# Kernel tuning notes

Measured on AMD Instinct MI355X. Metric: run time of the kernel, lower is better.

Reference implementation:

```python
import math
import jax, jax.numpy as jnp
from jax import lax
import numpy as np

D_MODEL = 2048
BATCH = 4
SEQ = 2048
DEPTH = 2

CHUNK = 64
EPS = 1e-6
NEG_INF = -1e30

S5_WIDTH = D_MODEL // 4
S5_GROUP = 16
S5_GROUPS = S5_WIDTH // S5_GROUP
S5_STATE = 64

SSD_WIDTH = D_MODEL // 2
SSD_HEAD_DIM = 64
SSD_HEADS = SSD_WIDTH // SSD_HEAD_DIM
SSD_STATE = 128
SSD_GROUPS = 4
SSD_CONV = 4
SSD_CONV_DIM = SSD_WIDTH + 2 * SSD_GROUPS * SSD_STATE

ATT_WIDTH = D_MODEL // 4
ATT_HEAD_DIM = 64
ATT_HEADS = ATT_WIDTH // ATT_HEAD_DIM
IDX_HEADS = 8
IDX_DIM = 64
TOPK = 256
Q_BLOCK = 128
N_BUCKETS = 32
MAX_DISTANCE = 128
ATT_SCALE = ATT_HEAD_DIM ** -0.5
IDX_W_SCALE = (IDX_HEADS * IDX_DIM) ** -0.5

D_MIX = S5_WIDTH + SSD_WIDTH + ATT_WIDTH
IN_SPLITS = (S5_WIDTH, S5_WIDTH,
             SSD_WIDTH, SSD_CONV_DIM, SSD_HEADS,
             ATT_WIDTH, ATT_HEAD_DIM, ATT_HEAD_DIM,
             IDX_HEADS * IDX_DIM, IDX_DIM, IDX_HEADS,
             ATT_WIDTH)
D_IN = sum(IN_SPLITS)


def rmsnorm(x, w):
    xf = x.astype(jnp.float32)
    y = xf * lax.rsqrt(jnp.mean(xf * xf, axis=-1, keepdims=True) + EPS)
    return (y * w.astype(jnp.float32)).astype(x.dtype)


def s5_combine(e1, e2):
    a1r, a1i, b1r, b1i = e1
    a2r, a2i, b2r, b2i = e2
    ar = a2r * a1r - a2i * a1i
    ai = a2r * a1i + a2i * a1r
    br = a2r * b1r - a2i * b1i + b2r
    bi = a2r * b1i + a2i * b1r + b2i
    return ar, ai, br, bi


def s5_mixer(u, A_re, A_im, log_dt, B_re, B_im, C_re, C_im, D, glu_w, glu_b):
    b, L, _ = u.shape
    ug = u.reshape(b, L, S5_GROUPS, S5_GROUP)
    dt = jnp.exp(log_dt)[:, None]
    lre = jnp.minimum(A_re, -1e-4)
    lim = A_im
    mag = jnp.exp(lre * dt)
    lbr = mag * jnp.cos(lim * dt)
    lbi = mag * jnp.sin(lim * dt)
    nr, ni = lbr - 1.0, lbi
    den = lre * lre + lim * lim
    fr = (nr * lre + ni * lim) / den
    fi = (ni * lre - nr * lim) / den
    bbr = fr[..., None] * B_re - fi[..., None] * B_im
    bbi = fr[..., None] * B_im + fi[..., None] * B_re
    bu_r = jnp.einsum('blgc,gpc->blgp', ug, bbr)
    bu_i = jnp.einsum('blgc,gpc->blgp', ug, bbi)
    a_r = jnp.broadcast_to(lbr[None, None], bu_r.shape)
    a_i = jnp.broadcast_to(lbi[None, None], bu_i.shape)
    _, _, xr, xi = lax.associative_scan(s5_combine, (a_r, a_i, bu_r, bu_i), axis=1)
    y = (jnp.einsum('blgp,gcp->blgc', xr, C_re) - jnp.einsum('blgp,gcp->blgc', xi, C_im)
         + D * ug)
    y = jax.nn.gelu(y.reshape(b, L, S5_WIDTH))
    return y * jax.nn.sigmoid(jnp.einsum('ble,ef->blf', y, glu_w) + glu_b)


def causal_depthwise_conv(x, w, bias):
    k = w.shape[0]
    out = lax.conv_general_dilated(x, w[:, None, :], window_strides=(1,), padding=[(k - 1, 0)],
                                   dimension_numbers=('NWC', 'WIO', 'NWC'),
                                   feature_group_count=x.shape[-1])
    return out + bias


def segsum(a):
    t = a.shape[-1]
    ar = jnp.broadcast_to(a[..., :, None], a.shape + (t,))
    strict = jnp.tril(jnp.ones((t, t), dtype=bool), -1)
    ss = jnp.cumsum(jnp.where(strict, ar, 0), axis=-2)
    return jnp.where(jnp.tril(jnp.ones((t, t), dtype=bool)), ss, -jnp.inf)


def ssd_chunked(xd, a, Bm, Cm):
    b, L, h, p = xd.shape
    n = Bm.shape[-1]
    nc = L // CHUNK
    xc = xd.reshape(b, nc, CHUNK, h, p)
    Bc = Bm.reshape(b, nc, CHUNK, h, n)
    Cc = Cm.reshape(b, nc, CHUNK, h, n)
    ac = jnp.moveaxis(a.reshape(b, nc, CHUNK, h), 3, 1)
    a_cs = jnp.cumsum(ac, axis=-1)
    scores = jnp.einsum('bclhn,bcshn->bhcls', Cc, Bc) * jnp.exp(segsum(ac))
    y_diag = jnp.einsum('bhcls,bcshp->bclhp', scores, xc)
    decay_to_end = jnp.exp(a_cs[..., -1:] - a_cs)
    chunk_states = jnp.einsum('bclhn,bhcl,bclhp->bchpn', Bc, decay_to_end, xc)
    chunk_decay = jnp.exp(a_cs[..., -1])

    def carry_state(state, inp):
        st, dec = inp
        return (state * dec[..., None, None] + st).astype(state.dtype), state

    init = jnp.zeros((b, h, p, n), xd.dtype)
    _, prev = lax.scan(carry_state, init,
                       (jnp.moveaxis(chunk_states, 1, 0), jnp.moveaxis(chunk_decay, 2, 0)))
    prev = jnp.moveaxis(prev, 0, 1)
    y_off = jnp.einsum('bclhn,bchpn,bhcl->bclhp', Cc, prev, jnp.exp(a_cs))
    return (y_diag + y_off).reshape(b, L, h, p)


def ssd_mixer(z, xbc, dt_raw, conv_w, conv_b, dt_bias, A_log, D, norm_w):
    b, L, _ = z.shape
    xbc = jax.nn.silu(causal_depthwise_conv(xbc, conv_w, conv_b))
    xs, Bm, Cm = jnp.split(xbc, [SSD_WIDTH, SSD_WIDTH + SSD_GROUPS * SSD_STATE], axis=-1)
    xs = xs.reshape(b, L, SSD_HEADS, SSD_HEAD_DIM)
    rep = SSD_HEADS // SSD_GROUPS
    Bm = jnp.repeat(Bm.reshape(b, L, SSD_GROUPS, SSD_STATE), rep, axis=2)
    Cm = jnp.repeat(Cm.reshape(b, L, SSD_GROUPS, SSD_STATE), rep, axis=2)
    dt = jax.nn.softplus(dt_raw + dt_bias)
    a = dt * (-jnp.exp(A_log))
    y = ssd_chunked(xs * dt[..., None], a, Bm, Cm) + xs * D[:, None]
    y = y.reshape(b, L, SSD_WIDTH)
    return rmsnorm(y * jax.nn.silu(z), norm_w)


def t5_bucket(rel):
    nb = N_BUCKETS // 2
    max_exact = nb // 2
    ret = jnp.where(rel > 0, nb, 0)
    n = jnp.abs(rel)
    nf = jnp.maximum(n, 1).astype(jnp.float32)
    large = max_exact + (jnp.log(nf / max_exact) / math.log(MAX_DISTANCE / max_exact)
                         * (nb - max_exact)).astype(jnp.int32)
    large = jnp.minimum(large, nb - 1)
    return ret + jnp.where(n < max_exact, n, large)


def gather_rows(src, idx):
    return jax.vmap(lambda s, i: s[i])(src, idx)


def dsa_attention(q, k, v, qi, ki, wi, rel_bias):
    b, L, h, dh = q.shape
    n_sel = min(TOPK, L // 4)
    nblk = L // Q_BLOCK
    key_chunk = jnp.arange(L) // CHUNK

    def to_blocks(arr):
        return jnp.moveaxis(arr.reshape((b, nblk, Q_BLOCK) + arr.shape[2:]), 1, 0)

    def one_block(args):
        qb, qib, wb, blk = args
        t = blk * Q_BLOCK + jnp.arange(Q_BLOCK)
        qc = t // CHUNK
        idx_logits = jnp.einsum('bqhd,bsd->bqhs', qib, ki).astype(jnp.float32)
        score = jnp.einsum('bqhs,bqh->bqs', jax.nn.relu(idx_logits), wb.astype(jnp.float32))
        admissible = key_chunk[None, :] <= qc[:, None]
        score = jnp.where(admissible[None], score, NEG_INF)
        _, sel = lax.top_k(score, n_sel)
        valid = (sel // CHUNK) <= qc[None, :, None]
        k_sel = gather_rows(k, sel)
        v_sel = gather_rows(v, sel)
        logits = jnp.einsum('bqhd,bqkd->bqhk', qb, k_sel).astype(jnp.float32) * ATT_SCALE
        bias = rel_bias[t5_bucket(sel - t[None, :, None])]
        logits = logits + jnp.moveaxis(bias, -1, 2).astype(jnp.float32)
        logits = jnp.where(valid[:, :, None, :], logits, NEG_INF)
        p = jax.nn.softmax(logits, axis=-1).astype(v.dtype)
        return jnp.einsum('bqhk,bqkd->bqhd', p, v_sel)

    out = lax.map(one_block, (to_blocks(q), to_blocks(qi), to_blocks(wi * IDX_W_SCALE),
                              jnp.arange(nblk)))
    return jnp.moveaxis(out, 0, 1).reshape(b, L, h * dh)


def setup_inputs(seed: int = 0) -> dict:
    key = jax.random.key(seed)
    ks = jax.random.split(key, 24)
    f32 = jnp.float32

    def nrm(k, shape, s):
        return s * jax.random.normal(k, shape, f32)

    x = jax.random.normal(ks[0], (BATCH, SEQ, D_MODEL), f32)
    norm_w = 1.0 + nrm(ks[1], (DEPTH, D_MODEL), 0.02)
    w_in = nrm(ks[2], (DEPTH, D_MODEL, D_IN), D_MODEL ** -0.5)
    n_idx = jnp.arange(S5_STATE, dtype=f32)
    s5_A_re = -0.5 + nrm(ks[3], (DEPTH, S5_GROUPS, S5_STATE), 0.01)
    s5_A_im = math.pi * n_idx + nrm(ks[4], (DEPTH, S5_GROUPS, S5_STATE), 0.01)
    s5_log_dt = jax.random.uniform(ks[5], (DEPTH, S5_GROUPS), f32, math.log(1e-3), math.log(1e-1))
    s5_B_re = nrm(ks[6], (DEPTH, S5_GROUPS, S5_STATE, S5_GROUP), (2 * S5_GROUP) ** -0.5)
    s5_B_im = nrm(ks[7], (DEPTH, S5_GROUPS, S5_STATE, S5_GROUP), (2 * S5_GROUP) ** -0.5)
    s5_C_re = nrm(ks[8], (DEPTH, S5_GROUPS, S5_GROUP, S5_STATE), S5_STATE ** -0.5)
    s5_C_im = nrm(ks[9], (DEPTH, S5_GROUPS, S5_GROUP, S5_STATE), S5_STATE ** -0.5)
    s5_D = nrm(ks[10], (DEPTH, S5_GROUPS, S5_GROUP), 0.5)
    s5_glu_w = nrm(ks[11], (DEPTH, S5_WIDTH, S5_WIDTH), S5_WIDTH ** -0.5)
    s5_glu_b = nrm(ks[12], (DEPTH, S5_WIDTH), 0.01)
    ssd_conv_w = nrm(ks[13], (DEPTH, SSD_CONV, SSD_CONV_DIM), SSD_CONV ** -0.5)
    ssd_conv_b = nrm(ks[14], (DEPTH, SSD_CONV_DIM), 0.01)
    dt0 = jnp.exp(jax.random.uniform(ks[15], (DEPTH, SSD_HEADS), f32, math.log(1e-3), math.log(1e-1)))
    ssd_dt_bias = dt0 + jnp.log(-jnp.expm1(-dt0))
    ssd_A_log = jnp.log(jax.random.uniform(ks[16], (DEPTH, SSD_HEADS), f32, 1.0, 16.0))
    ssd_D = 1.0 + nrm(ks[17], (DEPTH, SSD_HEADS), 0.1)
    ssd_norm_w = 1.0 + nrm(ks[18], (DEPTH, SSD_WIDTH), 0.02)
    rel_bias = nrm(ks[19], (N_BUCKETS, ATT_HEADS), 0.5)
    w_out = nrm(ks[20], (DEPTH, D_MIX, D_MODEL), D_MIX ** -0.5)
    final_norm_w = 1.0 + nrm(ks[21], (D_MODEL,), 0.02)
    return {'x': x, 'norm_w': norm_w, 'w_in': w_in,
            's5_A_re': s5_A_re, 's5_A_im': s5_A_im, 's5_log_dt': s5_log_dt,
            's5_B_re': s5_B_re, 's5_B_im': s5_B_im, 's5_C_re': s5_C_re, 's5_C_im': s5_C_im,
            's5_D': s5_D, 's5_glu_w': s5_glu_w, 's5_glu_b': s5_glu_b,
            'ssd_conv_w': ssd_conv_w, 'ssd_conv_b': ssd_conv_b, 'ssd_dt_bias': ssd_dt_bias,
            'ssd_A_log': ssd_A_log, 'ssd_D': ssd_D, 'ssd_norm_w': ssd_norm_w,
            'rel_bias': rel_bias, 'w_out': w_out, 'final_norm_w': final_norm_w}


def reference(x, norm_w, w_in, s5_A_re, s5_A_im, s5_log_dt, s5_B_re, s5_B_im, s5_C_re, s5_C_im,
              s5_D, s5_glu_w, s5_glu_b, ssd_conv_w, ssd_conv_b, ssd_dt_bias, ssd_A_log, ssd_D,
              ssd_norm_w, rel_bias, w_out, final_norm_w):
    b, L, _ = x.shape
    offsets = [int(o) for o in np.cumsum(IN_SPLITS)[:-1]]
    for l in range(DEPTH):
        h = rmsnorm(x, norm_w[l])
        proj = jnp.einsum('bld,de->ble', h, w_in[l])
        (s5_u, s5_z, ssd_z, ssd_xbc, ssd_dt, att_q, att_k, att_v,
         idx_q, idx_k, idx_w, att_z) = jnp.split(proj, offsets, axis=-1)
        y_s5 = s5_mixer(s5_u, s5_A_re[l], s5_A_im[l], s5_log_dt[l], s5_B_re[l], s5_B_im[l],
                        s5_C_re[l], s5_C_im[l], s5_D[l], s5_glu_w[l], s5_glu_b[l]) * jax.nn.silu(s5_z)
        y_ssd = ssd_mixer(ssd_z, ssd_xbc, ssd_dt, ssd_conv_w[l], ssd_conv_b[l], ssd_dt_bias[l],
                          ssd_A_log[l], ssd_D[l], ssd_norm_w[l])
        y_att = dsa_attention(att_q.reshape(b, L, ATT_HEADS, ATT_HEAD_DIM), att_k, att_v,
                              idx_q.reshape(b, L, IDX_HEADS, IDX_DIM), idx_k, idx_w,
                              rel_bias) * jax.nn.silu(att_z)
        mix = jnp.concatenate([y_s5, y_ssd, y_att], axis=-1)
        x = x + jnp.einsum('ble,ed->bld', mix, w_out[l])
    return rmsnorm(x, final_norm_w)
```

## Files before the change

### kernel.hip

```cpp
#include <hip/hip_runtime.h>
#include <cstdint>
#include <cstdio>
#include <hip/hip_cooperative_groups.h>
namespace cg = cooperative_groups;

__device__ __forceinline__ int otid() { int t = threadIdx.x; asm volatile("" : "+v"(t)); return t; }
__device__ __forceinline__ int obid() { int b = blockIdx.x; asm volatile("" : "+s"(b)); return b; }
namespace pg8 {
#define PG8_LAS __attribute__((address_space(3)))
typedef unsigned short bf16_t;
typedef short bf16x8 __attribute__((ext_vector_type(8)));
typedef float f32x4 __attribute__((ext_vector_type(4)));
typedef unsigned u32x4 __attribute__((ext_vector_type(4)));
constexpr int BM = 256, BK = 64, HALF = 128, HTB = HALF * BK * 2  , STAGE_BYTES = 8 * HTB, NXCD = 8, WGM = 8;

__host__ __device__ __forceinline__ int lds_byte(int r, int c) { const int st = (r >> 4) * 2 + (c >> 5), rr = r & 15, cc = c & 31, ob = rr * 64 + cc * 2; return st * 1024 + (ob ^ (((ob >> 9) & 1) << 5)); }
__host__ __device__ __forceinline__ void stage_rc(int b, int& R, int& C) { const int st = b / 1024, sb = b % 1024, swz = sb ^ (((sb >> 9) & 1) << 5); R = (st >> 1) * 16 + swz / 64; C = (st & 1) * 32 + (swz % 64) / 2; }
__host__ __device__ __forceinline__ int perm32(int rho) { const int n = rho >> 4, i = rho & 15; return 8 * (i >> 2) + 4 * n + (i & 3); }

struct Unit { int pm, pn; };
struct Gemm { const bf16_t* A; const bf16_t* Bt; int M, N, K; };

struct StaticOrder {
    int nM, nN, nwg, G, c;
    __host__ __device__ void init(int M, int N, int G_, int c_) { nM = M / BM; nN = N / BM; nwg = nM * nN; G = G_; c = c_; }
    __host__ __device__ bool next(int i, Unit& u) const {
        const long L = (long)i * G + c; if (L >= nwg) return false;
        int wgid = (int)L; { const int q = nwg / NXCD, r = nwg % NXCD, xcd = wgid % NXCD, off = wgid / NXCD; wgid = (xcd < r ? xcd * (q + 1) : r * (q + 1) + (xcd - r) * q) + off; }
        const int nig = WGM * nN, gid = wgid / nig, fm = gid * WGM, gsz = (nM - fm) < WGM ? (nM - fm) : WGM;
        u.pm = fm + ((wgid % nig) % gsz); u.pn = (wgid % nig) / gsz; return true;
    }
    __device__ __forceinline__ void a_ready(const Unit&) const {}
    __device__ __forceinline__ void done(const Unit&) const {}
};


__device__ __forceinline__ unsigned cvt_pk_bf16(float lo, float hi) { unsigned r; asm volatile("v_cvt_pk_bf16_f32 %0, %1, %2" : "=v"(r) : "v"(lo), "v"(hi)); return r; }
template <class Epi, class Sched, bool ALIGN_EPI = false, bool SP2 = false>
__device__ __forceinline__ void gemm_phase(PG8_LAS unsigned char* lds, const Gemm g, const Sched& S, const Epi& E) {
    const int tid = otid(), wid = __builtin_amdgcn_readfirstlane(tid >> 6), lane = tid & 63, wr = wid >> 2, wc = wid & 3, fr = lane & 15, fq = lane >> 4;
    const int K = g.K, nt = K / BK;
    unsigned voffA[2], voffB[2];
#pragma unroll
    for (int i = 0; i < 2; ++i) { int R, C; stage_rc(tid * 16 + i * 8192, R, C); const int Rb = Epi::PERM ? ((R & ~31) + perm32(R & 31)) : R;
        voffA[i] = (unsigned)(R * K + C) * 2u; voffB[i] = (unsigned)(Rb * K + C) * 2u; }
    const size_t kstep = (size_t)(BK * 2);
    const size_t hstep = (size_t)HALF * K * 2;
    const size_t tstep = 2 * hstep;
    const unsigned ldsw = (unsigned)wid * 1024u;
    const int aoff = lds_byte(wr * 64 + fr, fq * 8), boff = lds_byte(wc * 32 + fr, fq * 8);
#define PG8_SA(b, h) (((b) * 2 + (h)) * HTB)
#define PG8_SB(b, h) ((4 + (b) * 2 + (h)) * HTB)
#define PG8_STAGE(bufoff, gbase, voff) do { _Pragma("unroll") for (int _i = 0; _i < 2; ++_i) \
        __builtin_amdgcn_global_load_lds((const unsigned*)((const char*)(gbase) + (voff)[_i]), (PG8_LAS unsigned*)(lds + (bufoff) + ldsw + _i * 8192), 16, 0, 0); } while (0)
#define PG8_LDA(dst, b, h) do { _Pragma("unroll") for (int m = 0; m < 4; ++m) _Pragma("unroll") for (int k = 0; k < 2; ++k) dst[m][k] = *(const PG8_LAS bf16x8*)(lds + PG8_SA(b, h) + aoff + m * 2048 + k * 1024); } while (0)
#define PG8_LDB(dst, b, h) do { _Pragma("unroll") for (int n = 0; n < 2; ++n) _Pragma("unroll") for (int k = 0; k < 2; ++k) dst[n][k] = *(const PG8_LAS bf16x8*)(lds + PG8_SB(b, h) + boff + n * 2048 + k * 1024); } while (0)
#define PG8_MMA(ai, bj, At, Bt) do { __builtin_amdgcn_s_setprio(1); _Pragma("unroll") for (int m = 0; m < 4; ++m) _Pragma("unroll") for (int n = 0; n < 2; ++n) _Pragma("unroll") for (int k = 0; k < 2; ++k) \
        acc[ai][bj][m][n] = __builtin_amdgcn_mfma_f32_16x16x32_bf16(Bt[n][k], At[m][k], acc[ai][bj][m][n], 0, 0, 0); __builtin_amdgcn_s_setprio(0); } while (0)
#define PG8_WAIT_V(n) asm volatile("s_waitcnt vmcnt(" #n ")" ::: "memory")
#define PG8_WAIT_L(n) asm volatile("s_waitcnt lgkmcnt(" #n ")" ::: "memory")
#define PG8_BAR __builtin_amdgcn_s_barrier()
#define PG8_SCHED __builtin_amdgcn_sched_barrier(0)
    Unit cur, nxt; int ui = 0;
    if (!S.next(0, cur)) return;
    f32x4 acc[2][2][4][2];
#pragma unroll
    for (int a = 0; a < 2; ++a)
#pragma unroll
        for (int b = 0; b < 2; ++b)
#pragma unroll
            for (int m = 0; m < 4; ++m)
#pragma unroll
                for (int n = 0; n < 2; ++n) acc[a][b][m][n] = (f32x4){0.f, 0.f, 0.f, 0.f};
    bf16x8 At[4][2], B0[2][2], B1[2][2];
    const char* cA = (const char*)g.A + (size_t)cur.pm * tstep; const char* cB = (const char*)g.Bt + (size_t)cur.pn * tstep;
    S.a_ready(cur);
    if constexpr (SP2) {
        PG8_STAGE(PG8_SB(0, 0), cB, voffB); PG8_STAGE(PG8_SB(0, 1), cB + hstep, voffB); PG8_STAGE(PG8_SA(0, 0), cA, voffA); PG8_STAGE(PG8_SA(0, 1), cA + hstep, voffA);
        if (wr == 1) PG8_BAR;
        PG8_WAIT_V(2); PG8_BAR;
        PG8_STAGE(PG8_SB(1, 0), cB + kstep, voffB); PG8_STAGE(PG8_SA(1, 0), cA + kstep, voffA); PG8_STAGE(PG8_SB(1, 1), cB + hstep + kstep, voffB);
        PG8_WAIT_V(6); PG8_BAR;
    } else {
        PG8_STAGE(PG8_SB(0, 0), cB, voffB); PG8_STAGE(PG8_SA(0, 0), cA, voffA); PG8_STAGE(PG8_SB(0, 1), cB + hstep, voffB); PG8_STAGE(PG8_SA(0, 1), cA + hstep, voffA);
        if (wr == 1) PG8_BAR;
        PG8_WAIT_V(4); PG8_BAR;
        PG8_STAGE(PG8_SB(1, 0), cB + kstep, voffB); PG8_STAGE(PG8_SA(1, 0), cA + kstep, voffA); PG8_STAGE(PG8_SB(1, 1), cB + hstep + kstep, voffB);
        PG8_WAIT_V(6); PG8_BAR;
    }
    for (;;) {
        const bool has_next = S.next(ui + 1, nxt);
        const char* nA = has_next ? (const char*)g.A + (size_t)nxt.pm * tstep : cA; const char* nB = has_next ? (const char*)g.Bt + (size_t)nxt.pn * tstep : cB;
        for (int t = 0; t < nt; t += 2) {
            const bool last = (t == nt - 2);
            const char* a1 = cA + (size_t)(t + 1) * kstep;
            const char* a2 = last ? nA : cA + (size_t)(t + 2) * kstep; const char* b2 = last ? nB : cB + (size_t)(t + 2) * kstep;
            const char* a3 = a2 + kstep; const char* b3 = b2 + kstep;
            if (last && has_next) S.a_ready(nxt);
            if constexpr (SP2) {
            PG8_LDB(B0, 0, 0); PG8_LDB(B1, 0, 1); PG8_SCHED; PG8_LDA(At, 0, 0); PG8_STAGE(PG8_SA(1, 1), a1 + hstep, voffA);
            PG8_WAIT_V(8); PG8_WAIT_L(0); PG8_BAR; PG8_MMA(0, 0, At, B0); PG8_MMA(0, 1, At, B1); PG8_BAR; PG8_SCHED;
            PG8_LDA(At, 0, 1); PG8_STAGE(PG8_SB(0, 0), b2, voffB); PG8_STAGE(PG8_SB(0, 1), b2 + hstep, voffB); PG8_STAGE(PG8_SA(0, 0), a2, voffA);
            PG8_WAIT_V(8); PG8_WAIT_L(0); PG8_BAR; PG8_MMA(1, 0, At, B0); PG8_MMA(1, 1, At, B1); PG8_BAR; PG8_SCHED;
            PG8_LDB(B0, 1, 0); PG8_LDB(B1, 1, 1); PG8_SCHED; PG8_LDA(At, 1, 0); PG8_STAGE(PG8_SA(0, 1), a2 + hstep, voffA);
            PG8_WAIT_V(8); PG8_WAIT_L(0); PG8_BAR; PG8_MMA(0, 0, At, B0); PG8_MMA(0, 1, At, B1); PG8_BAR; PG8_SCHED;
            PG8_LDA(At, 1, 1); PG8_STAGE(PG8_SB(1, 0), b3, voffB); PG8_STAGE(PG8_SB(1, 1), b3 + hstep, voffB); PG8_STAGE(PG8_SA(1, 0), a3, voffA);
            PG8_WAIT_V(8); PG8_WAIT_L(0); PG8_BAR; PG8_MMA(1, 0, At, B0); PG8_MMA(1, 1, At, B1); PG8_BAR; PG8_SCHED;
            } else {
            PG8_LDB(B0, 0, 0); PG8_SCHED; PG8_LDA(At, 0, 0); PG8_STAGE(PG8_SA(1, 1), a1 + hstep, voffA);
            PG8_WAIT_L(8); PG8_BAR; PG8_WAIT_L(0); PG8_MMA(0, 0, At, B0); PG8_BAR; PG8_SCHED;
            PG8_LDB(B1, 0, 1); PG8_STAGE(PG8_SB(0, 0), b2, voffB);
            PG8_BAR; PG8_WAIT_L(0); PG8_MMA(0, 1, At, B1); PG8_BAR;
            PG8_LDA(At, 0, 1); PG8_STAGE(PG8_SA(0, 0), a2, voffA);
            PG8_BAR; PG8_WAIT_L(0); PG8_MMA(1, 0, At, B0); PG8_BAR; PG8_SCHED;
            PG8_STAGE(PG8_SB(0, 1), b2 + hstep, voffB);
            PG8_WAIT_V(6); PG8_BAR; PG8_MMA(1, 1, At, B1); PG8_BAR;
            PG8_LDB(B0, 1, 0); PG8_SCHED; PG8_LDA(At, 1, 0); PG8_STAGE(PG8_SA(0, 1), a2 + hstep, voffA);
            PG8_WAIT_L(8); PG8_BAR; PG8_WAIT_L(0); PG8_MMA(0, 0, At, B0); PG8_BAR; PG8_SCHED;
            PG8_LDB(B1, 1, 1); PG8_STAGE(PG8_SB(1, 0), b3, voffB);
            PG8_BAR; PG8_WAIT_L(0); PG8_MMA(0, 1, At, B1); PG8_BAR;
            PG8_LDA(At, 1, 1); PG8_STAGE(PG8_SA(1, 0), a3, voffA);
            PG8_BAR; PG8_WAIT_L(0); PG8_MMA(1, 0, At, B0); PG8_BAR; PG8_SCHED;
            PG8_STAGE(PG8_SB(1, 1), b3 + hstep, voffB);
            PG8_WAIT_V(6); PG8_BAR; PG8_MMA(1, 1, At, B1); PG8_BAR;
            }
        }
        if constexpr (ALIGN_EPI) { if (wr == 0) PG8_BAR; }
        if constexpr (!Epi::AFTER_DRAIN) { E(acc, cur, wr, wc, fr, fq); S.done(cur); }
        if (!has_next) break;
#pragma unroll
        for (int a = 0; a < 2; ++a)
#pragma unroll
            for (int b = 0; b < 2; ++b)
#pragma unroll
                for (int m = 0; m < 4; ++m)
#pragma unroll
                    for (int n = 0; n < 2; ++n) acc[a][b][m][n] = (f32x4){0.f, 0.f, 0.f, 0.f};
        cur = nxt; cA = nA; cB = nB; ++ui;
        if constexpr (ALIGN_EPI) { if (wr == 1) PG8_BAR; }
    }
    PG8_WAIT_V(0);
    if constexpr (!ALIGN_EPI) { if (wr == 0) PG8_BAR; }
    PG8_BAR;
    if constexpr (Epi::AFTER_DRAIN) { E.fused(acc, cur, wr, wc, fr, fq, lds, wid, lane); S.done(cur); }
#undef PG8_SA
#undef PG8_SB
#undef PG8_STAGE
#undef PG8_LDA
#undef PG8_LDB
#undef PG8_MMA
#undef PG8_WAIT_V
#undef PG8_WAIT_L
#undef PG8_BAR
#undef PG8_SCHED
}
}

constexpr int D_MODEL = 2048, BATCH = 4, SEQ = 2048, DEPTH = 2;
constexpr int M_TOK = BATCH * SEQ;
constexpr int D_IN = 5848;
constexpr float EPS = 1e-6f;
constexpr int PP = 5888;
constexpr int P_S5U = 0, P_S5Z = 512, P_SSDZ = 1024, P_XBC = 2048, P_AQ = 4096, P_IQ = 4608, P_AZ = 5120, P_AK = 5632, P_AV = 5696, P_IK = 5760, P_DT = 5824, P_IW = 5840;
constexpr int MX_S5 = 0, MX_SSD = 512, MX_ATT = 1536;

typedef unsigned short bf16;
typedef unsigned u32x4 __attribute__((ext_vector_type(4)));
typedef unsigned u32x2 __attribute__((ext_vector_type(2)));
typedef float f32x4 __attribute__((ext_vector_type(4)));
#define LAS __attribute__((address_space(3)))

constexpr size_t MiB = 1u << 20;
constexpr size_t WS_CTL = 0;
constexpr size_t WS_WIN = 2 * MiB;
constexpr size_t WIN_L = (size_t)PP * 2048 * 2;
constexpr size_t WS_WOUT = 48 * MiB;
constexpr size_t WOUT_L = (size_t)2048 * 2048 * 2;
constexpr size_t WS_WGLU = 64 * MiB;
constexpr size_t WGLU_L = (size_t)512 * 512 * 2;
constexpr size_t WS_S5P = 65 * MiB;
constexpr size_t WS_SIDE = 66 * MiB;
constexpr size_t WS_XB = 68 * MiB;
constexpr size_t WS_PROJ = 100 * MiB;
constexpr size_t WS_MIX = 192 * MiB;
constexpr size_t WS_YG = 224 * MiB;
constexpr size_t WS_DTS = 67 * MiB;
constexpr size_t WS_CS = WS_DTS + 512 * 1024;
constexpr size_t WS_XC = 232 * MiB;
constexpr size_t WS_XT1 = 264 * MiB;
constexpr size_t WS_XT2 = 280 * MiB;
constexpr size_t WS_BTR = 296 * MiB;
constexpr size_t WS_CST = 304 * MiB;
constexpr size_t WS_SSQ = 336 * MiB;
constexpr size_t WS_BTAB = 336 * MiB + 512 * 1024;
constexpr size_t WS_VF = 337 * MiB;
constexpr size_t WS_KF = 338 * MiB;
constexpr size_t WS_IKF = 339 * MiB;
constexpr size_t WS_END = 340 * MiB;
static_assert(WS_WIN + 2 * WIN_L <= WS_WOUT && WS_WOUT + 2 * WOUT_L <= WS_WGLU, "ws map");

struct Args {
    const float* in[22];
    float* out;
    unsigned char* ws;
};

__device__ __forceinline__ float bf2f(unsigned v) { return __uint_as_float(v << 16); }
__device__ __forceinline__ unsigned f2bf(float f) { unsigned u = __float_as_uint(f); return (u + 0x7fffu + ((u >> 16) & 1u)) >> 16; }
__device__ __forceinline__ unsigned pk2(float lo, float hi) { return f2bf(lo) | (f2bf(hi) << 16); }
__device__ __forceinline__ float4 ldbf4(const bf16* p) { const u32x2 u = *(const u32x2*)p; float4 r; r.x = __uint_as_float(u.x << 16); r.y = __uint_as_float(u.x & 0xffff0000u); r.z = __uint_as_float(u.y << 16); r.w = __uint_as_float(u.y & 0xffff0000u); return r; }
__device__ __forceinline__ void unpack8(const u32x4 u, float* f) {
    f[0] = __uint_as_float(u.x << 16); f[1] = __uint_as_float(u.x & 0xffff0000u); f[2] = __uint_as_float(u.y << 16); f[3] = __uint_as_float(u.y & 0xffff0000u);
    f[4] = __uint_as_float(u.z << 16); f[5] = __uint_as_float(u.z & 0xffff0000u); f[6] = __uint_as_float(u.w << 16); f[7] = __uint_as_float(u.w & 0xffff0000u);
}

__device__ __forceinline__ float wave_sum(float v) {
#pragma unroll
    for (int o = 1; o < 64; o <<= 1) v += __shfl_xor(v, o);
    return v;
}
__device__ __forceinline__ float wave_max(float v) {
#pragma unroll
    for (int o = 1; o < 64; o <<= 1) v = fmaxf(v, __shfl_xor(v, o));
    return v;
}
__device__ __forceinline__ float siluf(float x) { return x / (1.0f + expf(-x)); }
__device__ __forceinline__ float sigmoidf_(float x) { return 1.0f / (1.0f + expf(-x)); }
__device__ __forceinline__ float gelu_tanh(float x) { return 0.5f * x * (1.0f + tanhf(0.7978845608028654f * (x + 0.044715f * x * x * x))); }
__device__ __forceinline__ float softplusf_(float x) { return fmaxf(x, 0.f) + log1pf(expf(-fabsf(x))); }

struct EpiProj {
    static constexpr bool PERM = true, AFTER_DRAIN = false;
    bf16* P; float* side; bf16* VF; bf16* KF; bf16* IKF;
    __device__ __forceinline__ void operator()(const pg8::f32x4 (&acc)[2][2][4][2], const pg8::Unit& u, int wr, int wc, int fr, int fq) const {
        const int row0 = u.pm * 256 + wr * 64 + fr, col0 = u.pn * 256 + wc * 32 + 8 * fq;
        const bool last = (u.pn == 22);
        const bool sidew = last && (wc == 2) && (fq < 3);
#pragma unroll
        for (int ai = 0; ai < 2; ++ai)
#pragma unroll
            for (int m = 0; m < 4; ++m) {
                const int row = row0 + ai * 128 + m * 16;
                bf16* rowp = P + (size_t)row * PP + col0;
                const int bb = row >> 11, t = row & 2047;
#pragma unroll
                for (int bj = 0; bj < 2; ++bj) {
                    const pg8::f32x4 v0 = acc[ai][bj][m][0], v1 = acc[ai][bj][m][1];
                    u32x4 w; w.x = pg8::cvt_pk_bf16(v0[0], v0[1]); w.y = pg8::cvt_pk_bf16(v0[2], v0[3]); w.z = pg8::cvt_pk_bf16(v1[0], v1[1]); w.w = pg8::cvt_pk_bf16(v1[2], v1[3]);
                    *(u32x4*)(rowp + bj * 128) = w;
                    if (last) {
                        if (bj == 1 && sidew) { float* sp = side + (size_t)row * 32 + 8 * fq; *(pg8::f32x4*)sp = v0; *(pg8::f32x4*)(sp + 4) = v1; }
                        if (wc < 2) {
                            if (bj == 0) *(u32x4*)(KF + ((((size_t)(bb * 64 + (t >> 5)) * 2 + ((t >> 4) & 1)) * 2 + wc) * 64 + fq * 16 + (t & 15)) * 8) = w;
                            else *(u32x4*)(IKF + (((size_t)(bb * 128 + (t >> 4)) * 2 + wc) * 64 + fq * 16 + (t & 15)) * 8) = w;
                        } else if (bj == 0) {
                            const int kk32 = t & 31;
                            bf16* vp = VF + ((((size_t)(bb * 64 + (t >> 5)) * 4 + (wc - 2) * 2 + (fq >> 1)) * 64 + ((kk32 & 15) >> 2) * 16 + 8 * (fq & 1)) * 8) + (kk32 >> 4) * 4 + (kk32 & 3);
#pragma unroll
                            for (int e = 0; e < 4; ++e) { vp[e * 8] = (bf16)f2bf(v0[e]); vp[(4 + e) * 8] = (bf16)f2bf(v1[e]); }
                        }
                    }
                }
            }
    }
};
struct EpiOut {
    static constexpr bool PERM = false, AFTER_DRAIN = false;
    const float* base; float* out;
    __device__ __forceinline__ void operator()(const pg8::f32x4 (&acc)[2][2][4][2], const pg8::Unit& u, int wr, int wc, int fr, int fq) const {
        const int col0 = u.pn * 256 + wc * 32 + 4 * fq;
#pragma unroll
        for (int ai = 0; ai < 2; ++ai)
#pragma unroll
            for (int m = 0; m < 4; ++m) {
                const int r = u.pm * 256 + ai * 128 + wr * 64 + m * 16 + fr; const size_t off = (size_t)r * D_MODEL + col0;
#pragma unroll
                for (int bj = 0; bj < 2; ++bj)
#pragma unroll
                    for (int n = 0; n < 2; ++n) { const pg8::f32x4 bs = *(const pg8::f32x4*)(base + off + bj * 128 + n * 16); *(pg8::f32x4*)(out + off + bj * 128 + n * 16) = bs + acc[ai][bj][m][n]; }
            }
    }
};
struct EpiGlu {
    static constexpr bool PERM = true, AFTER_DRAIN = false;
    const bf16* yg; const bf16* proj; const float* gb; bf16* mix;
    __device__ __forceinline__ void operator()(const pg8::f32x4 (&acc)[2][2][4][2], const pg8::Unit& u, int wr, int wc, int fr, int fq) const {
        const int row0 = u.pm * 256 + wr * 64 + fr, col0 = u.pn * 256 + wc * 32 + 8 * fq;
#pragma unroll
        for (int ai = 0; ai < 2; ++ai)
#pragma unroll
            for (int m = 0; m < 4; ++m) {
                const int row = row0 + ai * 128 + m * 16;
#pragma unroll
                for (int bj = 0; bj < 2; ++bj) {
                    const int c = col0 + bj * 128;
                    float y[8], z[8], o[8];
                    unpack8(*(const u32x4*)(yg + (size_t)row * 512 + c), y);
                    unpack8(*(const u32x4*)(proj + (size_t)row * PP + P_S5Z + c), z);
                    const pg8::f32x4 b0 = *(const pg8::f32x4*)(gb + c), b1 = *(const pg8::f32x4*)(gb + c + 4);
                    const pg8::f32x4 v0 = acc[ai][bj][m][0] + b0, v1 = acc[ai][bj][m][1] + b1;
#pragma unroll
                    for (int j = 0; j < 4; ++j) { o[j] = y[j] * sigmoidf_(v0[j]) * siluf(z[j]); o[4 + j] = y[4 + j] * sigmoidf_(v1[j]) * siluf(z[4 + j]); }
                    u32x4 w; w.x = pk2(o[0], o[1]); w.y = pk2(o[2], o[3]); w.z = pk2(o[4], o[5]); w.w = pk2(o[6], o[7]);
                    *(u32x4*)(mix + (size_t)row * D_MODEL + MX_S5 + c) = w;
                }
            }
    }
};

__device__ __forceinline__ int win_src_col(int n) {
    if (n < 4096) return n;
    if (n < 4608) return n - 4096 + 4112;
    if (n < 5120) return n - 4608 + 4752;
    if (n < 5632) return n - 5120 + 5336;
    if (n < 5696) return n - 5632 + 4624;
    if (n < 5760) return n - 5696 + 4688;
    if (n < 5824) return n - 5760 + 5264;
    if (n < 5840) return n - 5824 + 4096;
    if (n < 5848) return n - 5840 + 5328;
    return -1;
}
template <int MODE>
__device__ __forceinline__ void transpose_item(const float* W, int K, int Nsrc, bf16* WT, float* scr, int kb, int nb, int lane) {
    const int k0 = 64 * kb, n0 = 32 * nb;
    const int nsrc = (MODE == 1) ? win_src_col(n0 + (lane & 31)) : (n0 + (lane & 31));
#pragma unroll 8
    for (int i = 0; i < 32; ++i) { const int kk = 2 * i + (lane >> 5); scr[kk * 33 + (lane & 31)] = (nsrc >= 0) ? W[(size_t)(k0 + kk) * Nsrc + nsrc] : 0.f; }
    asm volatile("s_waitcnt lgkmcnt(0)" ::: "memory");
    const int c = lane & 7;
#pragma unroll
    for (int j = 0; j < 4; ++j) { const int n = (lane >> 3) + 8 * j; const float* s = scr + (8 * c) * 33 + n;
        u32x4 o; o.x = pk2(s[0 * 33], s[1 * 33]); o.y = pk2(s[2 * 33], s[3 * 33]); o.z = pk2(s[4 * 33], s[5 * 33]); o.w = pk2(s[6 * 33], s[7 * 33]);
        *(u32x4*)(WT + (size_t)(n0 + n) * K + k0 + 8 * c) = o; }
    asm volatile("s_waitcnt lgkmcnt(0)" ::: "memory");
}

constexpr size_t S5P_LAM = 0, S5P_BBT = 64 * 1024, S5P_CT = 64 * 1024 + 256 * 1024;
__device__ __forceinline__ void phase_s5_params(const Args& a) {
    float* lam = (float*)(a.ws + WS_S5P + S5P_LAM);
    bf16* BBT = (bf16*)(a.ws + WS_S5P + S5P_BBT);
    bf16* CT = (bf16*)(a.ws + WS_S5P + S5P_CT);
    const int gt = obid() * 512 + otid();
    if (gt >= 2 * 32 * 64) return;
    const int l = gt / 2048, g = (gt / 64) % 32, p = gt % 64;
    const float A_re = a.in[3][gt], A_im = a.in[4][gt];
    const float dt = expf(a.in[5][l * 32 + g]);
    const float lre = fminf(A_re, -1e-4f), lim = A_im;
    const float mag = expf(lre * dt);
    const float lbr = mag * cosf(lim * dt), lbi = mag * sinf(lim * dt);
    const float nr = lbr - 1.0f, ni = lbi;
    const float den = lre * lre + lim * lim;
    const float fr = (nr * lre + ni * lim) / den, fi = (ni * lre - nr * lim) / den;
    lam[gt * 2] = lbr; lam[gt * 2 + 1] = lbi;
    for (int c = 0; c < 16; ++c) {
        const float Bre = a.in[6][gt * 16 + c], Bim = a.in[7][gt * 16 + c];
        BBT[((size_t)(l * 32 + g) * 128 + p) * 16 + c] = (bf16)f2bf(fr * Bre - fi * Bim);
        BBT[((size_t)(l * 32 + g) * 128 + 64 + p) * 16 + c] = (bf16)f2bf(fr * Bim + fi * Bre);
        CT[((size_t)(l * 32 + g) * 16 + c) * 128 + p] = (bf16)f2bf(a.in[8][((size_t)(l * 32 + g) * 16 + c) * 64 + p]);
        CT[((size_t)(l * 32 + g) * 16 + c) * 128 + 64 + p] = (bf16)f2bf(-a.in[9][((size_t)(l * 32 + g) * 16 + c) * 64 + p]);
    }
}

__device__ __forceinline__ void phase_rmsnorm_bf16(const float* X, const float* w, bf16* XB) {
    const int wave = otid() >> 6, lane = otid() & 63;
    const int nw = blockDim.x >> 6;
    for (int row = obid() * nw + wave; row < M_TOK; row += gridDim.x * nw) {
        const float4* xr = (const float4*)(X + (size_t)row * D_MODEL);
        float4 v[8]; float s = 0.f;
#pragma unroll
        for (int j = 0; j < 8; ++j) { v[j] = xr[lane + 64 * j]; s += v[j].x * v[j].x + v[j].y * v[j].y + v[j].z * v[j].z + v[j].w * v[j].w; }
        s = wave_sum(s);
        const float rs = 1.0f / sqrtf(s * (1.0f / D_MODEL) + EPS);
        u32x2* hr = (u32x2*)(XB + (size_t)row * D_MODEL);
#pragma unroll
        for (int j = 0; j < 8; ++j) { const float4 ww = ((const float4*)w)[lane + 64 * j];
            u32x2 o; o.x = pk2(v[j].x * rs * ww.x, v[j].y * rs * ww.y); o.y = pk2(v[j].z * rs * ww.z, v[j].w * rs * ww.w); hr[lane + 64 * j] = o; }
    }
}
__device__ __forceinline__ void phase_rmsnorm_f32(const float* X, const float* w, float* H) {
    const int wave = otid() >> 6, lane = otid() & 63;
    const int nw = blockDim.x >> 6;
    for (int row = obid() * nw + wave; row < M_TOK; row += gridDim.x * nw) {
        const float4* xr = (const float4*)(X + (size_t)row * D_MODEL);
        float4 v[8]; float s = 0.f;
#pragma unroll
        for (int j = 0; j < 8; ++j) { v[j] = xr[lane + 64 * j]; s += v[j].x * v[j].x + v[j].y * v[j].y + v[j].z * v[j].z + v[j].w * v[j].w; }
        s = wave_sum(s);
        const float rs = 1.0f / sqrtf(s * (1.0f / D_MODEL) + EPS);
        float4* hr = (float4*)(H + (size_t)row * D_MODEL);
#pragma unroll
        for (int j = 0; j < 8; ++j) { const float4 ww = ((const float4*)w)[lane + 64 * j];
            float4 o; o.x = v[j].x * rs * ww.x; o.y = v[j].y * rs * ww.y; o.z = v[j].z * rs * ww.z; o.w = v[j].w * rs * ww.w; hr[lane + 64 * j] = o; }
    }
}

__device__ __forceinline__ void phase_prologue(const Args& a, float* smem) {
    const int wave = otid() >> 6, lane = otid() & 63;
    float* scr = smem + wave * 4096;
    const int gw = obid() * 8 + wave, NGW = gridDim.x * 8;
    constexpr int I_IN = 32 * (PP / 32), I_OUT = 32 * 64, I_GLU = 8 * 16;
    constexpr int NIT = 2 * (I_IN + I_OUT + I_GLU);
    for (int it = gw; it < NIT; it += NGW) {
        int r = it; const int l = r / (I_IN + I_OUT + I_GLU); r -= l * (I_IN + I_OUT + I_GLU);
        if (r < I_IN) { transpose_item<1>(a.in[2] + (size_t)l * D_MODEL * D_IN, 2048, D_IN, (bf16*)(a.ws + WS_WIN + l * WIN_L), scr, r / (PP / 32), r % (PP / 32), lane); continue; }
        r -= I_IN;
        if (r < I_OUT) { transpose_item<0>(a.in[20] + (size_t)l * D_MODEL * D_MODEL, 2048, 2048, (bf16*)(a.ws + WS_WOUT + l * WOUT_L), scr, r / 64, r % 64, lane); continue; }
        r -= I_OUT;
        transpose_item<0>(a.in[11] + (size_t)l * 512 * 512, 512, 512, (bf16*)(a.ws + WS_WGLU + l * WGLU_L), scr, r / 16, r % 16, lane);
    }
    phase_s5_params(a);
    phase_rmsnorm_bf16(a.in[0], a.in[1], (bf16*)(a.ws + WS_XB));
}

typedef short bf16x8 __attribute__((ext_vector_type(8)));
typedef float f32x16 __attribute__((ext_vector_type(16)));
#define MFMA32(a, b, c) __builtin_amdgcn_mfma_f32_32x32x16_bf16((a), (b), (c), 0, 0, 0)
#define MFMA16(a, b, c) __builtin_amdgcn_mfma_f32_16x16x32_bf16((a), (b), (c), 0, 0, 0)
__device__ __forceinline__ int crow(int r, int hh) { return (r & 3) + 8 * (r >> 2) + 4 * hh; }
__device__ __forceinline__ bf16x8 ld16(const bf16* p) { return *(const bf16x8*)p; }
__device__ __forceinline__ bf16x8 ld8x2(const bf16* p0, const bf16* p1) { const u32x2 x = *(const u32x2*)p0, y = *(const u32x2*)p1; const u32x4 v = {x.x, x.y, y.x, y.y}; return __builtin_bit_cast(bf16x8, v); }
__device__ __forceinline__ f32x16 zero16() { f32x16 z;
#pragma unroll
    for (int i = 0; i < 16; ++i) z[i] = 0.f; return z; }

template <bool OUT>
__device__ __forceinline__ void s5_tile(const bf16* proj, bf16* yg, float* T, size_t row0, int g, int lane, const bf16x8 (&bb)[4], const bf16x8 (&ct)[4], float ar, float ai, float dd, float& xr, float& xi) {
    const int r = lane & 31, hh = lane >> 5, cc = lane & 15, q4 = lane >> 4;
    const bf16x8 uf = ld16(proj + (row0 + r) * PP + P_S5U + g * 16 + 8 * hh);
#pragma unroll
    for (int nb = 0; nb < 4; ++nb) {
        const f32x16 acc = MFMA32(uf, bb[nb], zero16());
#pragma unroll
        for (int rg = 0; rg < 16; ++rg) T[crow(rg, hh) * 132 + nb * 32 + r] = acc[rg];
    }
    asm volatile("s_waitcnt lgkmcnt(0)" ::: "memory");
#pragma unroll 8
    for (int t = 0; t < 32; ++t) {
        const float bur = T[t * 132 + lane], bui = T[t * 132 + 64 + lane];
        const float nxr = fmaf(ar, xr, fmaf(-ai, xi, bur));
        const float nxi = fmaf(ar, xi, fmaf(ai, xr, bui));
        xr = nxr; xi = nxi;
        if (OUT) { T[t * 132 + lane] = xr; T[t * 132 + 64 + lane] = xi; }
    }
    if (OUT) {
        asm volatile("s_waitcnt lgkmcnt(0)" ::: "memory");
#pragma unroll
        for (int mt = 0; mt < 2; ++mt) {
            f32x4 y = {0.f, 0.f, 0.f, 0.f};
#pragma unroll
            for (int kk = 0; kk < 4; ++kk) {
                const float* tp = T + (mt * 16 + cc) * 132 + kk * 32 + 8 * q4;
                const float4 f0 = *(const float4*)tp, f1 = *(const float4*)(tp + 4);
                u32x4 av; av.x = pk2(f0.x, f0.y); av.y = pk2(f0.z, f0.w); av.z = pk2(f1.x, f1.y); av.w = pk2(f1.z, f1.w);
                y = MFMA16(__builtin_bit_cast(bf16x8, av), ct[kk], y);
            }
#pragma unroll
            for (int rg = 0; rg < 4; ++rg) {
                const size_t row = row0 + mt * 16 + q4 * 4 + rg;
                const float ul = bf2f(proj[row * PP + P_S5U + g * 16 + cc]);
                yg[row * 512 + g * 16 + cc] = (bf16)f2bf(gelu_tanh(y[rg] + dd * ul));
            }
        }
    }
    asm volatile("s_waitcnt lgkmcnt(0)" ::: "memory");
}

__device__ __forceinline__ void phase_s5(const Args& a, int l, float* smem) {
    const bf16* proj = (const bf16*)(a.ws + WS_PROJ);
    bf16* yg = (bf16*)(a.ws + WS_YG);
    const float* lam = (const float*)(a.ws + WS_S5P + S5P_LAM) + (size_t)l * 32 * 64 * 2;
    const bf16* BBT = (const bf16*)(a.ws + WS_S5P + S5P_BBT) + (size_t)l * 32 * 128 * 16;
    const bf16* CT = (const bf16*)(a.ws + WS_S5P + S5P_CT) + (size_t)l * 32 * 16 * 128;
    const float* Dp = a.in[10] + (size_t)l * 512;
    const int tid = otid(), wave = tid >> 6, lane = tid & 63, r = lane & 31, hh = lane >> 5, cc = lane & 15, q4 = lane >> 4;
    float* T = smem + wave * 4224;
    float* segend = smem + 8 * 4224;
    for (int unit = obid(); unit < BATCH * 32; unit += gridDim.x) {
        const int b = unit >> 5, g = unit & 31;
        const float ar = lam[(g * 64 + lane) * 2], ai = lam[(g * 64 + lane) * 2 + 1];
        bf16x8 bb[4], ct[4];
#pragma unroll
        for (int nb = 0; nb < 4; ++nb) bb[nb] = ld16(BBT + ((size_t)(g * 128 + nb * 32 + r)) * 16 + 8 * hh);
#pragma unroll
        for (int kk = 0; kk < 4; ++kk) ct[kk] = ld16(CT + ((size_t)(g * 16 + cc)) * 128 + kk * 32 + 8 * q4);
        const float dd = Dp[g * 16 + cc];
        __syncthreads();
        float xr = 0.f, xi = 0.f;
        const size_t rowb = (size_t)b * SEQ + wave * 256;
#pragma unroll 1
        for (int tile = 0; tile < 8; ++tile) s5_tile<false>(proj, yg, T, rowb + tile * 32, g, lane, bb, ct, ar, ai, dd, xr, xi);
        segend[wave * 128 + lane] = xr; segend[wave * 128 + 64 + lane] = xi;
        __syncthreads();
        float pr = ar, pi = ai;
#pragma unroll
        for (int i = 0; i < 8; ++i) { const float t = pr * pr - pi * pi; pi = 2.f * pr * pi; pr = t; }
        float cr = 0.f, ci = 0.f;
        for (int w2 = 0; w2 < wave; ++w2) { const float sr = segend[w2 * 128 + lane], si = segend[w2 * 128 + 64 + lane]; const float t = pr * cr - pi * ci + sr; ci = pr * ci + pi * cr + si; cr = t; }
        xr = cr; xi = ci;
#pragma unroll 1
        for (int tile = 0; tile < 8; ++tile) s5_tile<true>(proj, yg, T, rowb + tile * 32, g, lane, bb, ct, ar, ai, dd, xr, xi);
    }
}


__device__ __forceinline__ void phase_ssd_pre(const Args& a, int l, float* smem) {
    const bf16* proj = (const bf16*)(a.ws + WS_PROJ);
    const float* side = (const float*)(a.ws + WS_SIDE);
    float* DTS = (float*)(a.ws + WS_DTS); float* CS = (float*)(a.ws + WS_CS);
    bf16* XC = (bf16*)(a.ws + WS_XC); bf16* XT1 = (bf16*)(a.ws + WS_XT1); bf16* XT2 = (bf16*)(a.ws + WS_XT2); bf16* BTR = (bf16*)(a.ws + WS_BTR);
    const float* cw = a.in[13] + (size_t)l * 4 * 2048;
    const float* cb = a.in[14] + (size_t)l * 2048;
    float* dtl = smem; float* csl = smem + 1024;
    const int tid = otid(), wave = tid >> 6, lane = tid & 63;
    for (int u = obid(); u < 512; u += gridDim.x) {
        const int b = u >> 7, c = (u >> 2) & 31, q = u & 3;
        const size_t row0 = (size_t)b * SEQ + c * 64;
        __syncthreads();
#pragma unroll
        for (int k = 0; k < 2; ++k) {
            const int h = wave * 2 + k;
            const float dtv = softplusf_(side[(row0 + lane) * 32 + h] + a.in[15][l * 16 + h]);
            float v = dtv * (-expf(a.in[16][l * 16 + h]));
#pragma unroll
            for (int o = 1; o < 64; o <<= 1) { const float t = __shfl_up(v, o); if (lane >= o) v += t; }
            dtl[lane * 16 + h] = dtv; csl[lane * 16 + h] = v;
            if (q == 0) { DTS[(row0 + lane) * 16 + h] = dtv; CS[(row0 + lane) * 16 + h] = v; }
        }
        __syncthreads();
        const int cp = tid & 255, th = tid >> 8, ch = q * 512 + 2 * cp;
        float w0[4], w1[4];
#pragma unroll
        for (int k = 0; k < 4; ++k) { w0[k] = cw[k * 2048 + ch]; w1[k] = cw[k * 2048 + ch + 1]; }
        const float b0 = cb[ch], b1 = cb[ch + 1];
        const bf16* pcol = proj + P_XBC + ch;
        float xa[11], xb[11];
#pragma unroll
        for (int i = 0; i < 3; ++i) {
            const int t = th * 32 - 3 + i;
            unsigned v = 0u; if (c * 64 + t >= 0) v = *(const unsigned*)(pcol + (row0 + t) * PP);
            xa[i] = __uint_as_float(v << 16); xb[i] = __uint_as_float(v & 0xffff0000u);
        }
        const int hx = ch >> 6;
#pragma unroll 1
        for (int grp = 0; grp < 4; ++grp) {
            const int t0 = th * 32 + grp * 8;
#pragma unroll
            for (int i = 0; i < 8; ++i) { const unsigned v = *(const unsigned*)(pcol + (row0 + t0 + i) * PP); xa[3 + i] = __uint_as_float(v << 16); xb[3 + i] = __uint_as_float(v & 0xffff0000u); }
            float ya[8], yb[8];
#pragma unroll
            for (int i = 0; i < 8; ++i) {
                float s0 = b0, s1 = b1;
#pragma unroll
                for (int k = 0; k < 4; ++k) { s0 = fmaf(w0[k], xa[i + k], s0); s1 = fmaf(w1[k], xb[i + k], s1); }
                ya[i] = siluf(s0); yb[i] = siluf(s1);
                *(unsigned*)(XC + (row0 + t0 + i) * 2048 + ch) = pk2(ya[i], yb[i]);
            }
            if (q < 2) {
                bf16* d1 = XT1 + ((size_t)b * 1024 + ch) * 2048 + c * 64 + t0;
                bf16* d2 = XT2 + ((size_t)b * 1024 + ch) * 2048 + c * 64 + t0;
                u32x4 o; o.x = pk2(ya[0], ya[1]); o.y = pk2(ya[2], ya[3]); o.z = pk2(ya[4], ya[5]); o.w = pk2(ya[6], ya[7]); *(u32x4*)d1 = o;
                o.x = pk2(yb[0], yb[1]); o.y = pk2(yb[2], yb[3]); o.z = pk2(yb[4], yb[5]); o.w = pk2(yb[6], yb[7]); *(u32x4*)(d1 + 2048) = o;
                float wg[8]; const float cend = csl[63 * 16 + hx];
#pragma unroll
                for (int i = 0; i < 8; ++i) wg[i] = dtl[(t0 + i) * 16 + hx] * expf(cend - csl[(t0 + i) * 16 + hx]);
                o.x = pk2(ya[0] * wg[0], ya[1] * wg[1]); o.y = pk2(ya[2] * wg[2], ya[3] * wg[3]); o.z = pk2(ya[4] * wg[4], ya[5] * wg[5]); o.w = pk2(ya[6] * wg[6], ya[7] * wg[7]); *(u32x4*)d2 = o;
                o.x = pk2(yb[0] * wg[0], yb[1] * wg[1]); o.y = pk2(yb[2] * wg[2], yb[3] * wg[3]); o.z = pk2(yb[4] * wg[4], yb[5] * wg[5]); o.w = pk2(yb[6] * wg[6], yb[7] * wg[7]); *(u32x4*)(d2 + 2048) = o;
            } else if (q == 2) {
                bf16* d1 = BTR + ((size_t)b * 512 + (ch - 1024)) * 2048 + c * 64 + t0;
                u32x4 o; o.x = pk2(ya[0], ya[1]); o.y = pk2(ya[2], ya[3]); o.z = pk2(ya[4], ya[5]); o.w = pk2(ya[6], ya[7]); *(u32x4*)d1 = o;
                o.x = pk2(yb[0], yb[1]); o.y = pk2(yb[2], yb[3]); o.z = pk2(yb[4], yb[5]); o.w = pk2(yb[6], yb[7]); *(u32x4*)(d1 + 2048) = o;
            }
#pragma unroll
            for (int i = 0; i < 3; ++i) { xa[i] = xa[8 + i]; xb[i] = xb[8 + i]; }
        }
    }
}

__device__ __forceinline__ void phase_ssd1(const Args& a) {
    const bf16* XT2 = (const bf16*)(a.ws + WS_XT2); const bf16* BTR = (const bf16*)(a.ws + WS_BTR); bf16* CST = (bf16*)(a.ws + WS_CST);
    const int tid = otid(), wave = tid >> 6, lane = tid & 63, r = lane & 31, hh = lane >> 5;
    for (int u = obid() * 8 + wave; u < 2048; u += gridDim.x * 8) {
        const int b = u >> 9, c = (u >> 4) & 31, h = u & 15, g = h >> 2;
        bf16x8 af[2][4];
#pragma unroll
        for (int pb = 0; pb < 2; ++pb)
#pragma unroll
            for (int kk = 0; kk < 4; ++kk) af[pb][kk] = ld16(XT2 + ((size_t)b * 1024 + h * 64 + pb * 32 + r) * 2048 + c * 64 + kk * 16 + 8 * hh);
        bf16* outb = CST + ((size_t)((b * 32 + c) * 16 + h)) * 64 * 128;
#pragma unroll 1
        for (int nb = 0; nb < 4; ++nb) {
            bf16x8 bfr[4];
#pragma unroll
            for (int kk = 0; kk < 4; ++kk) bfr[kk] = ld16(BTR + ((size_t)b * 512 + g * 128 + nb * 32 + r) * 2048 + c * 64 + kk * 16 + 8 * hh);
#pragma unroll
            for (int pb = 0; pb < 2; ++pb) {
                f32x16 acc = zero16();
#pragma unroll
                for (int kk = 0; kk < 4; ++kk) acc = MFMA32(af[pb][kk], bfr[kk], acc);
#pragma unroll
                for (int rg = 0; rg < 16; ++rg) outb[(pb * 32 + crow(rg, hh)) * 128 + nb * 32 + r] = (bf16)f2bf(acc[rg]);
            }
        }
    }
}

__device__ __forceinline__ void phase_ssd2(const Args& a) {
    const float* CS = (const float*)(a.ws + WS_CS); bf16* CST = (bf16*)(a.ws + WS_CST);
    for (int e = obid() * 512 + otid(); e < 4 * 16 * 64 * 32; e += gridDim.x * 512) {
        const int b = e >> 15, h = (e >> 11) & 15, pn = e & 2047;
        float st0 = 0.f, st1 = 0.f, st2 = 0.f, st3 = 0.f;
        u32x2* ptr = (u32x2*)(CST + ((size_t)(b * 32 * 16 + h)) * 8192 + (size_t)pn * 4);
        u32x2 nxt = *ptr;
#pragma unroll 1
        for (int c = 0; c < 32; ++c) {
            const u32x2 cur = nxt;
            if (c + 1 < 32) nxt = *(ptr + (size_t)(c + 1) * 16 * 8192 / 4);
            const float dec = expf(CS[((size_t)b * SEQ + c * 64 + 63) * 16 + h]);
            u32x2 o; o.x = pk2(st0, st1); o.y = pk2(st2, st3);
            *(ptr + (size_t)c * 16 * 8192 / 4) = o;
            st0 = fmaf(st0, dec, __uint_as_float(cur.x << 16)); st1 = fmaf(st1, dec, __uint_as_float(cur.x & 0xffff0000u));
            st2 = fmaf(st2, dec, __uint_as_float(cur.y << 16)); st3 = fmaf(st3, dec, __uint_as_float(cur.y & 0xffff0000u));
        }
    }
}

__device__ __forceinline__ void phase_ssd3(const Args& a, int l, float* smem) {
    const bf16* proj = (const bf16*)(a.ws + WS_PROJ);
    const bf16* XC = (const bf16*)(a.ws + WS_XC); const bf16* XT1 = (const bf16*)(a.ws + WS_XT1); const bf16* PREV = (const bf16*)(a.ws + WS_CST);
    const float* DTS = (const float*)(a.ws + WS_DTS); const float* CS = (const float*)(a.ws + WS_CS);
    float* SSQ = (float*)(a.ws + WS_SSQ); bf16* mix = (bf16*)(a.ws + WS_MIX);
    const int tid = otid(), wave = tid >> 6, lane = tid & 63, r = lane & 31, hh = lane >> 5;
    float* ybuf = smem + wave * 4480;
    float* csl = ybuf + 64 * 68; float* dtl = csl + 64;
    for (int u = obid() * 8 + wave; u < 2048; u += gridDim.x * 8) {
        const int b = u >> 9, c = (u >> 4) & 31, h = u & 15, g = h >> 2;
        const size_t row0 = (size_t)b * SEQ + c * 64;
        csl[lane] = CS[(row0 + lane) * 16 + h]; dtl[lane] = DTS[(row0 + lane) * 16 + h];
        asm volatile("s_waitcnt lgkmcnt(0)" ::: "memory");
        const float Dh = a.in[17][l * 16 + h];
        const bf16* prevb = PREV + ((size_t)((b * 32 + c) * 16 + h)) * 64 * 128;
#pragma unroll 1
        for (int lb = 0; lb < 2; ++lb) {
            bf16x8 cf[8];
#pragma unroll
            for (int kk = 0; kk < 8; ++kk) cf[kk] = ld16(XC + (row0 + lb * 32 + r) * 2048 + 1536 + g * 128 + kk * 16 + 8 * hh);
            f32x16 yo[2]; yo[0] = zero16(); yo[1] = zero16();
#pragma unroll
            for (int pb = 0; pb < 2; ++pb)
#pragma unroll
                for (int kk = 0; kk < 8; ++kk) { const bf16x8 pf = ld16(prevb + (pb * 32 + r) * 128 + kk * 16 + 8 * hh); yo[pb] = MFMA32(pf, cf[kk], yo[pb]); }
            const float csL = csl[lb * 32 + r];
            const float eL = expf(csL);
            f32x16 yd[2]; yd[0] = zero16(); yd[1] = zero16();
#pragma unroll 1
            for (int sb = 0; sb <= lb; ++sb) {
                f32x16 gt = zero16();
#pragma unroll
                for (int kk = 0; kk < 8; ++kk) { const bf16x8 bfm = ld16(XC + (row0 + sb * 32 + r) * 2048 + 1024 + g * 128 + kk * 16 + 8 * hh); gt = MFMA32(bfm, cf[kk], gt); }
                const int lcol = lb * 32 + r;
#pragma unroll
                for (int rg = 0; rg < 16; ++rg) { const int sidx = sb * 32 + crow(rg, hh); const float v = gt[rg] * expf(fminf(csL - csl[sidx], 0.f)) * dtl[sidx]; gt[rg] = (sidx <= lcol) ? v : 0.f; }
#pragma unroll
                for (int s16 = 0; s16 < 2; ++s16) {
                    u32x4 sv; sv.x = pk2(gt[8 * s16 + 0], gt[8 * s16 + 1]); sv.y = pk2(gt[8 * s16 + 2], gt[8 * s16 + 3]); sv.z = pk2(gt[8 * s16 + 4], gt[8 * s16 + 5]); sv.w = pk2(gt[8 * s16 + 6], gt[8 * s16 + 7]);
                    const bf16x8 sf = __builtin_bit_cast(bf16x8, sv);
#pragma unroll
                    for (int pb = 0; pb < 2; ++pb) {
                        const bf16* xp = XT1 + ((size_t)b * 1024 + h * 64 + pb * 32 + r) * 2048 + c * 64 + sb * 32 + 16 * s16 + 4 * hh;
                        const bf16x8 xf = ld8x2(xp, xp + 8);
                        yd[pb] = MFMA32(xf, sf, yd[pb]);
                    }
                }
            }
#pragma unroll
            for (int pb = 0; pb < 2; ++pb)
#pragma unroll
                for (int rg = 0; rg < 16; ++rg) ybuf[(lb * 32 + r) * 68 + pb * 32 + crow(rg, hh)] = yd[pb][rg] + eL * yo[pb][rg];
        }
        asm volatile("s_waitcnt lgkmcnt(0)" ::: "memory");
#pragma unroll 1
        for (int it = 0; it < 8; ++it) {
            const int lrow = it * 8 + (lane >> 3), p8 = (lane & 7) * 8;
            const size_t row = row0 + lrow;
            const float4 y0 = *(const float4*)(ybuf + lrow * 68 + p8), y1 = *(const float4*)(ybuf + lrow * 68 + p8 + 4);
            float x8[8], z8[8];
            unpack8(*(const u32x4*)(XC + row * 2048 + h * 64 + p8), x8);
            unpack8(*(const u32x4*)(proj + row * PP + P_SSDZ + h * 64 + p8), z8);
            const float yy[8] = {y0.x, y0.y, y0.z, y0.w, y1.x, y1.y, y1.z, y1.w};
            float o[8]; float ss = 0.f;
#pragma unroll
            for (int j = 0; j < 8; ++j) { o[j] = (yy[j] + Dh * x8[j]) * siluf(z8[j]); ss = fmaf(o[j], o[j], ss); }
            ss += __shfl_xor(ss, 1); ss += __shfl_xor(ss, 2); ss += __shfl_xor(ss, 4);
            if ((lane & 7) == 0) SSQ[row * 16 + h] = ss;
            u32x4 w; w.x = pk2(o[0], o[1]); w.y = pk2(o[2], o[3]); w.z = pk2(o[4], o[5]); w.w = pk2(o[6], o[7]);
            *(u32x4*)(mix + row * D_MODEL + MX_SSD + h * 64 + p8) = w;
        }
        asm volatile("s_waitcnt lgkmcnt(0)" ::: "memory");
    }
}

__device__ __forceinline__ void phase_ssd_norm(const Args& a, int l) {
    const float* SSQ = (const float*)(a.ws + WS_SSQ);
    bf16* mix = (bf16*)(a.ws + WS_MIX);
    const float* nwp = a.in[18] + (size_t)l * 1024;
    const int tid = otid(), wave = tid >> 6, lane = tid & 63;
    for (int row = obid() * 8 + wave; row < M_TOK; row += gridDim.x * 8) {
        float s = (lane < 16) ? SSQ[(size_t)row * 16 + lane] : 0.f;
        s = wave_sum(s);
        const float rs = 1.0f / sqrtf(s * (1.0f / 1024.f) + EPS);
#pragma unroll
        for (int j = 0; j < 2; ++j) {
            bf16* p = mix + (size_t)row * D_MODEL + MX_SSD + (lane + 64 * j) * 8;
            float v[8]; unpack8(*(const u32x4*)p, v);
            const float4 w0 = *(const float4*)(nwp + (lane + 64 * j) * 8), w1 = *(const float4*)(nwp + (lane + 64 * j) * 8 + 4);
            u32x4 o; o.x = pk2(v[0] * rs * w0.x, v[1] * rs * w0.y); o.y = pk2(v[2] * rs * w0.z, v[3] * rs * w0.w); o.z = pk2(v[4] * rs * w1.x, v[5] * rs * w1.y); o.w = pk2(v[6] * rs * w1.z, v[7] * rs * w1.w);
            *(u32x4*)p = o;
        }
    }
}

__device__ __forceinline__ int t5_bucket(int rel) {
    const int ret = rel > 0 ? 16 : 0; const int n = rel < 0 ? -rel : rel;
    if (n < 8) return ret + n;
    const int e = 31 - __clz(n);
    int v = 8 + 2 * (e - 3) + ((n * n) >= (1 << (2 * e + 1)) ? 1 : 0);
    return ret + (v < 15 ? v : 15);
}

__device__ __forceinline__ void phase_btab(const Args& a) {
    float* bt = (float*)(a.ws + WS_BTAB);
    for (int i = obid() * 512 + otid(); i < 8 * 4096; i += gridDim.x * 512) { const int h = i >> 12, rel = (i & 4095) - 2048; bt[i] = a.in[19][t5_bucket(rel) * 8 + h] * 1.4426950408889634f; }
}

typedef float f32x4v __attribute__((ext_vector_type(4)));
constexpr int SC_STRIDE = 2052;
__device__ __forceinline__ unsigned cvtpk(float lo, float hi) { unsigned r; asm("v_cvt_pk_bf16_f32 %0, %1, %2" : "=v"(r) : "v"(lo), "v"(hi)); return r; }
__device__ __forceinline__ float rows_max(float x) {
    auto r = __builtin_amdgcn_permlane32_swap(__float_as_uint(x), __float_as_uint(x), false, false); x = fmaxf(__uint_as_float(r[0]), __uint_as_float(r[1]));
    auto q = __builtin_amdgcn_permlane16_swap(__float_as_uint(x), __float_as_uint(x), false, false); return fmaxf(__uint_as_float(q[0]), __uint_as_float(q[1]));
}
__device__ __forceinline__ float rows_sum(float x) {
    auto r = __builtin_amdgcn_permlane32_swap(__float_as_uint(x), __float_as_uint(x), false, false); x = __uint_as_float(r[0]) + __uint_as_float(r[1]);
    auto q = __builtin_amdgcn_permlane16_swap(__float_as_uint(x), __float_as_uint(x), false, false); return __uint_as_float(q[0]) + __uint_as_float(q[1]);
}
__device__ __forceinline__ int wave_isum(int x) {
    x += __builtin_amdgcn_update_dpp(0, x, 0x111, 0xf, 0xf, true);
    x += __builtin_amdgcn_update_dpp(0, x, 0x112, 0xf, 0xf, true);
    x += __builtin_amdgcn_update_dpp(0, x, 0x114, 0xf, 0xf, true);
    x += __builtin_amdgcn_update_dpp(0, x, 0x118, 0xf, 0xf, true);
    x += __builtin_amdgcn_update_dpp(0, x, 0x142, 0xa, 0xf, false);
    x += __builtin_amdgcn_update_dpp(0, x, 0x143, 0xc, 0xf, false);
    return __builtin_amdgcn_readlane(x, 63);
}
__device__ __forceinline__ unsigned wave_umin(unsigned v) {
#pragma unroll
    for (int o = 1; o < 64; o <<= 1) { const unsigned t = (unsigned)__shfl_xor((int)v, o); v = t < v ? t : v; }
    return v;
}
__device__ __forceinline__ unsigned wave_umax(unsigned v) {
#pragma unroll
    for (int o = 1; o < 64; o <<= 1) { const unsigned t = (unsigned)__shfl_xor((int)v, o); v = t > v ? t : v; }
    return v;
}
template <int NW>
__device__ __forceinline__ void dsa_select2(const float* sc, unsigned long long* msk, int q0, int c, int lane) {
    unsigned ka[NW], kb[NW];
    unsigned mna = 0xffffffffu, mxa = 0u, mnb = 0xffffffffu, mxb = 0u;
#pragma unroll
    for (int r = 0; r < NW; ++r) {
        ka[r] = 0u; kb[r] = 0u;
        if (r <= c) {
            const unsigned ua = __float_as_uint(sc[q0 * SC_STRIDE + r * 64 + lane]), ub = __float_as_uint(sc[(q0 + 1) * SC_STRIDE + r * 64 + lane]);
            ka[r] = (ua & 0x80000000u) ? ~ua : (ua | 0x80000000u); kb[r] = (ub & 0x80000000u) ? ~ub : (ub | 0x80000000u);
            mna = ka[r] < mna ? ka[r] : mna; mxa = ka[r] > mxa ? ka[r] : mxa; mnb = kb[r] < mnb ? kb[r] : mnb; mxb = kb[r] > mxb ? kb[r] : mxb;
        }
    }
    unsigned loa = __builtin_amdgcn_readfirstlane(wave_umin(mna)), hia = __builtin_amdgcn_readfirstlane(wave_umax(mxa));
    unsigned lob = __builtin_amdgcn_readfirstlane(wave_umin(mnb)), hib = __builtin_amdgcn_readfirstlane(wave_umax(mxb));
    bool fa = (loa == hia), fb = (lob == hib), exa = false, exb = false;
    unsigned Ta = loa, Tb = lob;
    while (!(fa && fb)) {
        const unsigned da = hia - loa, db = hib - lob;
        const unsigned mida = loa + (da >> 1) + (da & 1u), midb = lob + (db >> 1) + (db & 1u);
        int cnt = 0;
#pragma unroll
        for (int r = 0; r < NW; ++r) { cnt += (ka[r] >= mida) ? 1 : 0; cnt += (kb[r] >= midb) ? 65536 : 0; }
        const int tot = wave_isum(cnt);
        const int ta = tot & 0xffff, tb = tot >> 16;
        if (!fa) { if (ta >= 256) loa = mida; else hia = mida - 1u; if (ta == 256) { fa = true; exa = true; Ta = mida; } else if (loa == hia) { fa = true; Ta = loa; } }
        if (!fb) { if (tb >= 256) lob = midb; else hib = midb - 1u; if (tb == 256) { fb = true; exb = true; Tb = midb; } else if (lob == hib) { fb = true; Tb = lob; } }
    }
#pragma unroll
    for (int qq = 0; qq < 2; ++qq) {
        const unsigned T = qq ? Tb : Ta; const bool ex = qq ? exb : exa;
        unsigned long long* mq = msk + (q0 + qq) * 32;
        if (ex) {
#pragma unroll
            for (int r = 0; r < NW; ++r) if (r <= c) { const unsigned long long m = __ballot((qq ? kb[r] : ka[r]) >= T); if (lane == 0) mq[r] = m; }
        } else {
            int cgt = 0;
#pragma unroll
            for (int r = 0; r < NW; ++r) cgt += ((qq ? kb[r] : ka[r]) > T) ? 1 : 0;
            int need = 256 - wave_isum(cgt);
#pragma unroll
            for (int r = 0; r < NW; ++r) if (r <= c) {
                const unsigned kv = qq ? kb[r] : ka[r];
                const unsigned long long gm = __ballot(kv > T); unsigned long long em = __ballot(kv == T);
                const int pc = __popcll(em);
                if (pc <= need) need -= pc;
                else { while (__popcll(em) > need) em &= ~(1ull << (63 - __clzll((long long)em))); need = 0; }
                if (lane == 0) mq[r] = gm | em;
            }
        }
    }
}
__device__ __forceinline__ void dsa_unit(const Args& a, int unit, float* smem) {
    const bf16* proj = (const bf16*)(a.ws + WS_PROJ);
    const float* side = (const float*)(a.ws + WS_SIDE);
    const bf16* VF = (const bf16*)(a.ws + WS_VF); const bf16* KF = (const bf16*)(a.ws + WS_KF); const bf16* IKF = (const bf16*)(a.ws + WS_IKF);
    const float* BT = (const float*)(a.ws + WS_BTAB);
    bf16* mix = (bf16*)(a.ws + WS_MIX);
    float* sc = smem;
    unsigned long long* msk = (unsigned long long*)(smem + 16 * SC_STRIDE);
    const int tid = otid(), wave = tid >> 6, lane = tid & 63, cc = lane & 15, q4 = lane >> 4;
    const int b = unit >> 7, q16 = unit & 127, c = q16 >> 2, nk = 64 * (c + 1);
    const int tq0 = q16 * 16;
    const size_t rowb = (size_t)b * SEQ, rowq = rowb + tq0;
    __syncthreads();
    {
        bf16x8 aq[8][2]; float wq[4][8];
#pragma unroll
        for (int h = 0; h < 8; ++h)
#pragma unroll
            for (int kk = 0; kk < 2; ++kk) aq[h][kk] = ld16(proj + (rowq + cc) * PP + P_IQ + h * 64 + kk * 32 + 8 * q4);
#pragma unroll
        for (int rg = 0; rg < 4; ++rg) {
            const float4 w0 = *(const float4*)(side + (rowq + q4 * 4 + rg) * 32 + 16), w1 = *(const float4*)(side + (rowq + q4 * 4 + rg) * 32 + 20);
            const float sc_ = 0.044194173824159216f;
            wq[rg][0] = w0.x * sc_; wq[rg][1] = w0.y * sc_; wq[rg][2] = w0.z * sc_; wq[rg][3] = w0.w * sc_; wq[rg][4] = w1.x * sc_; wq[rg][5] = w1.y * sc_; wq[rg][6] = w1.z * sc_; wq[rg][7] = w1.w * sc_;
        }
        const int nkb = 4 * (c + 1);
        const bf16* ikb = IKF + (size_t)b * 128 * 2 * 512 + lane * 8;
        bf16x8 nb0 = ld16(ikb + (size_t)wave * 1024), nb1 = ld16(ikb + (size_t)wave * 1024 + 512);
#pragma unroll 1
        for (int kb = wave; kb < nkb; kb += 8) {
            const int key0 = kb * 16;
            const bf16x8 bk0 = nb0, bk1 = nb1;
            { const int kn = (kb + 8 < nkb) ? kb + 8 : kb; nb0 = ld16(ikb + (size_t)kn * 1024); nb1 = ld16(ikb + (size_t)kn * 1024 + 512); }
            f32x4v s4 = {0.f, 0.f, 0.f, 0.f};
#pragma unroll
            for (int h = 0; h < 8; ++h) {
                f32x4v acc = {0.f, 0.f, 0.f, 0.f};
                acc = MFMA16(aq[h][0], bk0, acc); acc = MFMA16(aq[h][1], bk1, acc);
#pragma unroll
                for (int rg = 0; rg < 4; ++rg) s4[rg] = fmaf(fmaxf(acc[rg], 0.f), wq[rg][h], s4[rg]);
            }
#pragma unroll
            for (int rg = 0; rg < 4; ++rg) sc[(q4 * 4 + rg) * SC_STRIDE + key0 + cc] = s4[rg] + 0.0f;
        }
    }
    __syncthreads();
    if (nk <= 256) {
        if (lane <= c) { msk[(wave * 2) * 32 + lane] = ~0ull; msk[(wave * 2 + 1) * 32 + lane] = ~0ull; }
    } else if (c < 8) dsa_select2<8>(sc, msk, wave * 2, c, lane);
    else if (c < 16) dsa_select2<16>(sc, msk, wave * 2, c, lane);
    else if (c < 24) dsa_select2<24>(sc, msk, wave * 2, c, lane);
    else dsa_select2<32>(sc, msk, wave * 2, c, lane);
    __syncthreads();
    {
        const int h = wave;
        const bf16x8 bq0 = ld16(proj + (rowq + cc) * PP + P_AQ + h * 64 + 8 * q4), bq1 = ld16(proj + (rowq + cc) * PP + P_AQ + h * 64 + 32 + 8 * q4);
        f32x4v o[4];
#pragma unroll
        for (int dt = 0; dt < 4; ++dt) o[dt] = (f32x4v){0.f, 0.f, 0.f, 0.f};
        float m = -INFINITY, lsum = 0.f;
        const float* bbp = BT + h * 4096 + 2048 - (tq0 + cc) + q4 * 4;
        const int nst = 2 * (c + 1);
        const bf16* kfb = KF + (size_t)b * 64 * 2048 + lane * 8;
        const bf16* vfb = VF + (size_t)b * 64 * 2048 + lane * 8;
        const unsigned long long* mrow = msk + cc * 32;
        struct CSet { bf16x8 k00, k01, k10, k11, v0, v1, v2, v3; float4 ba, bb; };
#define DSA_LOAD(S, ks_) do { const bf16* kp_ = kfb + (size_t)(ks_) * 2048; const bf16* vp_ = vfb + (size_t)(ks_) * 2048; \
        S.k00 = ld16(kp_); S.k01 = ld16(kp_ + 512); S.k10 = ld16(kp_ + 1024); S.k11 = ld16(kp_ + 1536); \
        S.v0 = ld16(vp_); S.v1 = ld16(vp_ + 512); S.v2 = ld16(vp_ + 1024); S.v3 = ld16(vp_ + 1536); \
        S.ba = *(const float4*)(bbp + (ks_) * 32); S.bb = *(const float4*)(bbp + (ks_) * 32 + 16); asm volatile("" ::: "memory"); } while (0)
#define DSA_STEP(S, ks_) do { const int kbase_ = (ks_) * 32; \
        f32x4v s0 = {0.f, 0.f, 0.f, 0.f}, s1 = {0.f, 0.f, 0.f, 0.f}; \
        s0 = MFMA16(S.k00, bq0, s0); s0 = MFMA16(S.k01, bq1, s0); s1 = MFMA16(S.k10, bq0, s1); s1 = MFMA16(S.k11, bq1, s1); \
        const unsigned long long mw_ = mrow[kbase_ >> 6]; const unsigned bits_ = (unsigned)(mw_ >> ((kbase_ & 63) + q4 * 4)); \
        const float bia_[8] = {S.ba.x, S.ba.y, S.ba.z, S.ba.w, S.bb.x, S.bb.y, S.bb.z, S.bb.w}; \
        float lg_[8]; float mx_ = -INFINITY; \
        _Pragma("unroll") for (int rg = 0; rg < 4; ++rg) { \
            lg_[rg] = ((bits_ >> rg) & 1u) ? fmaf(s0[rg], 0.18033688011112042f, bia_[rg]) : -INFINITY; \
            lg_[4 + rg] = ((bits_ >> (16 + rg)) & 1u) ? fmaf(s1[rg], 0.18033688011112042f, bia_[4 + rg]) : -INFINITY; \
            mx_ = fmaxf(mx_, fmaxf(lg_[rg], lg_[4 + rg])); } \
        mx_ = rows_max(mx_); \
        if (__any(mx_ > m)) { const float mn_ = fmaxf(m, mx_); const float al_ = (mn_ == -INFINITY) ? 1.f : __builtin_amdgcn_exp2f(m - mn_); m = mn_; lsum *= al_; \
            _Pragma("unroll") for (int dt = 0; dt < 4; ++dt) o[dt] = o[dt] * al_; } \
        const float msub_ = (m == -INFINITY) ? 0.f : m; \
        float p_[8]; float ps_ = 0.f; \
        _Pragma("unroll") for (int jj = 0; jj < 8; ++jj) { p_[jj] = __builtin_amdgcn_exp2f(lg_[jj] - msub_); ps_ += p_[jj]; } \
        lsum += ps_; \
        u32x4 pv_; pv_.x = cvtpk(p_[0], p_[1]); pv_.y = cvtpk(p_[2], p_[3]); pv_.z = cvtpk(p_[4], p_[5]); pv_.w = cvtpk(p_[6], p_[7]); \
        const bf16x8 pf_ = __builtin_bit_cast(bf16x8, pv_); \
        o[0] = MFMA16(S.v0, pf_, o[0]); o[1] = MFMA16(S.v1, pf_, o[1]); o[2] = MFMA16(S.v2, pf_, o[2]); o[3] = MFMA16(S.v3, pf_, o[3]); } while (0)
        CSet SA, SB;
        DSA_LOAD(SA, 0);
#pragma unroll 1
        for (int ks = 0; ks < nst; ks += 2) {
            DSA_LOAD(SB, ks + 1);
            DSA_STEP(SA, ks);
            { const int kn = (ks + 2 < nst) ? ks + 2 : ks; DSA_LOAD(SA, kn); }
            DSA_STEP(SB, ks + 1);
        }
#undef DSA_LOAD
#undef DSA_STEP
        lsum = rows_sum(lsum);
        const float inv = 1.0f / lsum;
#pragma unroll
        for (int dt = 0; dt < 4; ++dt) {
            const int d0 = dt * 16 + q4 * 4;
            const float4 z = ldbf4(proj + (rowq + cc) * PP + P_AZ + h * 64 + d0);
            u32x2 w; w.x = pk2(o[dt][0] * inv * siluf(z.x), o[dt][1] * inv * siluf(z.y)); w.y = pk2(o[dt][2] * inv * siluf(z.z), o[dt][3] * inv * siluf(z.w));
            *(u32x2*)(mix + (rowq + cc) * D_MODEL + MX_ATT + h * 64 + d0) = w;
        }
    }
}
__device__ __forceinline__ void phase_dsa(const Args& a, int l, float* smem) {
    unsigned* ctr = (unsigned*)(a.ws + WS_CTL) + 15360 + 64 * l;
    volatile int* slot = (volatile int*)(smem + (147456 - 192) / 4);
    for (;;) {
        __syncthreads();
        if (otid() == 0) *slot = (int)__hip_atomic_fetch_add(ctr, 1u, __ATOMIC_RELAXED, __HIP_MEMORY_SCOPE_AGENT);
        __syncthreads();
        const int u = *slot;
        if (u >= 512) break;
        const int c = 31 - (u >> 4), r = u & 15;
        dsa_unit(a, (r >> 2) * 128 + c * 4 + (r & 3), smem);
    }
}

#define XB_TMO      128
#define XB_XCNT(j)  (256  + 64 * (j))
#define XB_XSUB(j)  (1280 + 64 * (j))
#define XB_XGEN(j)  (2304 + 64 * (j))
#define XB_TOP      3328
#define XB_TOPGEN   3392
#define XCD_BAR_WORDS 3456
#define XB_SPIN_CAP (1u << 18)

__device__ __forceinline__ unsigned xb_ld(unsigned* p)              { return __hip_atomic_load(p, __ATOMIC_RELAXED, __HIP_MEMORY_SCOPE_AGENT); }
__device__ __forceinline__ unsigned xb_add(unsigned* p, unsigned v) { return __hip_atomic_fetch_add(p, v, __ATOMIC_RELAXED, __HIP_MEMORY_SCOPE_AGENT); }
__device__ __forceinline__ unsigned xb_xcc_id() { return (unsigned)__builtin_amdgcn_s_getreg((3 << 11) | 20) & 0xFu; }
#define XB_SPIN(cond, bar) do { unsigned _sp = 0; while (cond) { __builtin_amdgcn_s_sleep(1); \
    if ((++_sp & 255u) == 0u) { if (xb_ld(&(bar)[XB_TMO])) break; if (_sp > XB_SPIN_CAP) { atomicAdd(&(bar)[XB_TMO], 1u); break; } } } } while (0)

struct XcdBarrier {
    unsigned* bar; unsigned x;
    volatile LAS unsigned* st;
};

__device__ __forceinline__ XcdBarrier xcd_barrier_post(unsigned* bar, volatile LAS unsigned* st) {
    XcdBarrier b; b.bar = bar; b.x = xb_xcc_id(); b.st = st;
    if (threadIdx.x == 0) (void)xb_add(&bar[XB_XCNT(b.x)], 1u);
    return b;
}
__device__ __forceinline__ void xcd_barrier_complete(unsigned* bar, unsigned x, unsigned& nloc, unsigned& nx) {
    const unsigned G = gridDim.x * gridDim.y * gridDim.z;
    unsigned sum, cnt, mine, sp = 0u;
    for (;;) {
        sum = 0u; cnt = 0u; mine = 0u;
#pragma unroll
        for (unsigned j = 0; j < 16; ++j) { const unsigned c = xb_ld(&bar[XB_XCNT(j)]); sum += c; cnt += (c > 0u) ? 1u : 0u; mine = (j == x) ? c : mine; }
        if (sum == G) break;
        __builtin_amdgcn_s_sleep(1);
        if ((++sp & 255u) == 0u) { if (xb_ld(&bar[XB_TMO])) break; if (sp > XB_SPIN_CAP) { atomicAdd(&bar[XB_TMO], 1u); break; } }
    }
    nloc = mine > 0u ? mine : 1u; nx = cnt > 0u ? cnt : 1u;
}

__device__ __forceinline__ void xcd_barrier(const XcdBarrier& b) {
    asm volatile("s_waitcnt vmcnt(0)" ::: "memory");
    __syncthreads();
    if (threadIdx.x == 0) {
        unsigned* bar = b.bar;
        __builtin_amdgcn_s_waitcnt(0);
        unsigned nloc = b.st[0], nx = b.st[1];
        if (nloc == 0u) { xcd_barrier_complete(bar, b.x, nloc, nx); b.st[0] = nloc; b.st[1] = nx; }
        const unsigned old = xb_add(&bar[XB_XSUB(b.x)], 1u);
        const unsigned gen = old / nloc;
        if (old + 1u == (gen + 1u) * nloc) {
            __builtin_amdgcn_fence(__ATOMIC_RELEASE, "agent");
            asm volatile("s_waitcnt vmcnt(0)" ::: "memory");
            const unsigned og = xb_add(&bar[XB_TOP], 1u);
            const unsigned tg = og / nx;
            if (og + 1u == (tg + 1u) * nx) xb_add(&bar[XB_TOPGEN], 1u);
            else XB_SPIN(xb_ld(&bar[XB_TOPGEN]) == tg, bar);
            __builtin_amdgcn_fence(__ATOMIC_ACQUIRE, "agent");
            xb_add(&bar[XB_XGEN(b.x)], 1u);
            asm volatile("s_waitcnt vmcnt(0)" ::: "memory");
        } else {
            XB_SPIN(xb_ld(&bar[XB_XGEN(b.x)]) == gen, bar);
            __builtin_amdgcn_fence(__ATOMIC_ACQUIRE, "agent");
            asm volatile("s_waitcnt vmcnt(0)" ::: "memory");
        }
    }
    __syncthreads();
}


constexpr int LDS_BYTES = 147456;
__global__ void __launch_bounds__(512, 2) mk_fwd(Args a) {
    extern __shared__ __attribute__((aligned(16))) unsigned char lds[];
    float* smem = (float*)lds;
    cg::grid_group grid = cg::this_grid();
    const int G = gridDim.x;
    volatile LAS unsigned* MISC = (volatile LAS unsigned*)((LAS unsigned char*)lds + (LDS_BYTES - 256));
    if (threadIdx.x < 64) MISC[threadIdx.x] = 0u;
    __syncthreads();
    XcdBarrier bar = xcd_barrier_post((unsigned*)(a.ws + WS_CTL) + 4096, MISC + 8);
    bf16* XB = (bf16*)(a.ws + WS_XB); bf16* PROJ = (bf16*)(a.ws + WS_PROJ); bf16* MIX = (bf16*)(a.ws + WS_MIX); bf16* YG = (bf16*)(a.ws + WS_YG);
    phase_prologue(a, smem);
    phase_btab(a);
    grid.sync();
    for (int l = 0; l < DEPTH; ++l) {
        const float* xcur = (l == 0) ? a.in[0] : a.out;
        {
            pg8::Gemm g{XB, (const bf16*)(a.ws + WS_WIN + l * WIN_L), M_TOK, PP, D_MODEL}; pg8::StaticOrder S; S.init(M_TOK, PP, G, obid());
            EpiProj E{PROJ, (float*)(a.ws + WS_SIDE), (bf16*)(a.ws + WS_VF), (bf16*)(a.ws + WS_KF), (bf16*)(a.ws + WS_IKF)};
            pg8::gemm_phase<EpiProj, pg8::StaticOrder, true, true>((LAS unsigned char*)lds, g, S, E);
        }
        xcd_barrier(bar);
        phase_s5(a, l, smem);
        phase_ssd_pre(a, l, smem);
        phase_dsa(a, l, smem);
        xcd_barrier(bar);
        {
            pg8::Gemm g{YG, (const bf16*)(a.ws + WS_WGLU + l * WGLU_L), M_TOK, 512, 512}; pg8::StaticOrder S; S.init(M_TOK, 512, G, obid());
            EpiGlu E{YG, PROJ, a.in[12] + (size_t)l * 512, MIX};
            pg8::gemm_phase<EpiGlu, pg8::StaticOrder, true, true>((LAS unsigned char*)lds, g, S, E);
        }
        phase_ssd1(a);
        xcd_barrier(bar);
        phase_ssd2(a);
        xcd_barrier(bar);
        phase_ssd3(a, l, smem);
        xcd_barrier(bar);
        phase_ssd_norm(a, l);
        xcd_barrier(bar);
        {
            pg8::Gemm g{MIX, (const bf16*)(a.ws + WS_WOUT + l * WOUT_L), M_TOK, D_MODEL, D_MODEL}; pg8::StaticOrder S; S.init(M_TOK, D_MODEL, G, obid());
            EpiOut E{xcur, a.out};
            pg8::gemm_phase<EpiOut, pg8::StaticOrder, true, true>((LAS unsigned char*)lds, g, S, E);
        }
        xcd_barrier(bar);
        if (l + 1 < DEPTH) { phase_rmsnorm_bf16(a.out, a.in[1] + (size_t)(l + 1) * D_MODEL, XB); xcd_barrier(bar); }
    }
    phase_rmsnorm_f32(a.out, a.in[21], a.out);
}

extern "C" void kernel_launch(void* const* d_in, const int* in_sizes, int n_in, void* d_out, int out_size, void* d_ws, size_t ws_size, hipStream_t stream) {
    if (n_in != 22 || out_size != M_TOK * D_MODEL || ws_size < WS_END) {
        fprintf(stderr, "kernel_launch: unexpected problem: n_in %d out %d ws %zu\n", n_in, out_size, ws_size);
        return;
    }
    static int grid_blocks = 0;
    if (!grid_blocks) {
        int dev = 0, cus = 0, per_cu = 0;
        (void)hipGetDevice(&dev);
        (void)hipDeviceGetAttribute(&cus, hipDeviceAttributeMultiprocessorCount, dev);
        (void)hipFuncSetAttribute((const void*)mk_fwd, hipFuncAttributeMaxDynamicSharedMemorySize, LDS_BYTES);
        (void)hipOccupancyMaxActiveBlocksPerMultiprocessor(&per_cu, (const void*)mk_fwd, 512, LDS_BYTES);
        if (per_cu < 1) fprintf(stderr, "kernel_launch: occupancy query says %d blocks/CU\n", per_cu);
        grid_blocks = cus;
    }
    Args a{};
    for (int i = 0; i < 22; ++i) a.in[i] = (const float*)d_in[i];
    a.out = (float*)d_out; a.ws = (unsigned char*)d_ws;
    (void)hipMemsetAsync((char*)d_ws + WS_CTL, 0, 65536, stream);
    void* args[] = {&a};
    hipError_t e = hipLaunchCooperativeKernel((void*)mk_fwd, dim3(grid_blocks), dim3(512), args, LDS_BYTES, stream);
    if (e != hipSuccess) fprintf(stderr, "cooperative launch failed: %s (grid %d)\n", hipGetErrorString(e), grid_blocks);
}
```

Measured before the change: 1.370 ms.

## Fuse RMSNorm into projection GEMM epilogues and speed up several phases

The output GEMM epilogue now also writes the bf16 cast of the residual and per-tile partial sums of squares. The standalone rmsnorm phase and its grid barrier are removed. The norm weight is folded into the transposed input-projection weights, and the row scale is applied in the projection epilogue. Alongside this, sigmoid, silu and gelu switch to fast exp2/rcp intrinsics, pk2 uses the hardware bf16 pack instruction, and expf becomes __expf. Loads in the S5, SSD conv and SSD state-scan loops are prefetched or batched ahead of use. This cuts memory passes and a barrier per layer but adds register pressure and small accuracy differences.

```diff
diff --git a/kernel.hip b/kernel.hip
--- a/kernel.hip
+++ b/kernel.hip
@@ -193,6 +193,7 @@
 constexpr size_t WS_CST = 304 * MiB;
 constexpr size_t WS_SSQ = 336 * MiB;
 constexpr size_t WS_BTAB = 336 * MiB + 512 * 1024;
+constexpr size_t WS_SSQX = 336 * MiB + 768 * 1024;
 constexpr size_t WS_VF = 337 * MiB;
 constexpr size_t WS_KF = 338 * MiB;
 constexpr size_t WS_IKF = 339 * MiB;
@@ -207,7 +208,7 @@
 
 __device__ __forceinline__ float bf2f(unsigned v) { return __uint_as_float(v << 16); }
 __device__ __forceinline__ unsigned f2bf(float f) { unsigned u = __float_as_uint(f); return (u + 0x7fffu + ((u >> 16) & 1u)) >> 16; }
-__device__ __forceinline__ unsigned pk2(float lo, float hi) { return f2bf(lo) | (f2bf(hi) << 16); }
+__device__ __forceinline__ unsigned pk2(float lo, float hi) { unsigned r; asm("v_cvt_pk_bf16_f32 %0, %1, %2" : "=v"(r) : "v"(lo), "v"(hi)); return r; }
 __device__ __forceinline__ float4 ldbf4(const bf16* p) { const u32x2 u = *(const u32x2*)p; float4 r; r.x = __uint_as_float(u.x << 16); r.y = __uint_as_float(u.x & 0xffff0000u); r.z = __uint_as_float(u.y << 16); r.w = __uint_as_float(u.y & 0xffff0000u); return r; }
 __device__ __forceinline__ void unpack8(const u32x4 u, float* f) {
     f[0] = __uint_as_float(u.x << 16); f[1] = __uint_as_float(u.x & 0xffff0000u); f[2] = __uint_as_float(u.y << 16); f[3] = __uint_as_float(u.y & 0xffff0000u);
@@ -224,14 +225,18 @@
     for (int o = 1; o < 64; o <<= 1) v = fmaxf(v, __shfl_xor(v, o));
     return v;
 }
-__device__ __forceinline__ float siluf(float x) { return x / (1.0f + expf(-x)); }
-__device__ __forceinline__ float sigmoidf_(float x) { return 1.0f / (1.0f + expf(-x)); }
-__device__ __forceinline__ float gelu_tanh(float x) { return 0.5f * x * (1.0f + tanhf(0.7978845608028654f * (x + 0.044715f * x * x * x))); }
+__device__ __forceinline__ float rows_sum4(float x) {
+    auto r = __builtin_amdgcn_permlane32_swap(__float_as_uint(x), __float_as_uint(x), false, false); x = __uint_as_float(r[0]) + __uint_as_float(r[1]);
+    auto q = __builtin_amdgcn_permlane16_swap(__float_as_uint(x), __float_as_uint(x), false, false); return __uint_as_float(q[0]) + __uint_as_float(q[1]);
+}
+__device__ __forceinline__ float sigmoidf_(float x) { return __builtin_amdgcn_rcpf(1.0f + __builtin_amdgcn_exp2f(-1.4426950408889634f * x)); }
+__device__ __forceinline__ float siluf(float x) { return x * sigmoidf_(x); }
+__device__ __forceinline__ float gelu_tanh(float x) { return x * sigmoidf_(1.5957691216057308f * (x + 0.044715f * x * x * x)); }
 __device__ __forceinline__ float softplusf_(float x) { return fmaxf(x, 0.f) + log1pf(expf(-fabsf(x))); }
 
 struct EpiProj {
     static constexpr bool PERM = true, AFTER_DRAIN = false;
-    bf16* P; float* side; bf16* VF; bf16* KF; bf16* IKF;
+    bf16* P; float* side; bf16* VF; bf16* KF; bf16* IKF; const float* ssqx;
     __device__ __forceinline__ void operator()(const pg8::f32x4 (&acc)[2][2][4][2], const pg8::Unit& u, int wr, int wc, int fr, int fq) const {
         const int row0 = u.pm * 256 + wr * 64 + fr, col0 = u.pn * 256 + wc * 32 + 8 * fq;
         const bool last = (u.pn == 22);
@@ -243,9 +248,11 @@
                 const int row = row0 + ai * 128 + m * 16;
                 bf16* rowp = P + (size_t)row * PP + col0;
                 const int bb = row >> 11, t = row & 2047;
+                const pg8::f32x4 q0 = *(const pg8::f32x4*)(ssqx + (size_t)row * 8), q1 = *(const pg8::f32x4*)(ssqx + (size_t)row * 8 + 4);
+                const float rs = 1.0f / sqrtf(((q0[0] + q0[1]) + (q0[2] + q0[3]) + (q1[0] + q1[1]) + (q1[2] + q1[3])) * (1.0f / D_MODEL) + EPS);
 #pragma unroll
                 for (int bj = 0; bj < 2; ++bj) {
-                    const pg8::f32x4 v0 = acc[ai][bj][m][0], v1 = acc[ai][bj][m][1];
+                    const pg8::f32x4 v0 = acc[ai][bj][m][0] * rs, v1 = acc[ai][bj][m][1] * rs;
                     u32x4 w; w.x = pg8::cvt_pk_bf16(v0[0], v0[1]); w.y = pg8::cvt_pk_bf16(v0[2], v0[3]); w.z = pg8::cvt_pk_bf16(v1[0], v1[1]); w.w = pg8::cvt_pk_bf16(v1[2], v1[3]);
                     *(u32x4*)(rowp + bj * 128) = w;
                     if (last) {
@@ -264,21 +271,35 @@
             }
     }
 };
-struct EpiOut {
-    static constexpr bool PERM = false, AFTER_DRAIN = false;
-    const float* base; float* out;
-    __device__ __forceinline__ void operator()(const pg8::f32x4 (&acc)[2][2][4][2], const pg8::Unit& u, int wr, int wc, int fr, int fq) const {
+struct EpiOutNorm {
+    static constexpr bool PERM = false, AFTER_DRAIN = true;
+    const float* base; float* out; bf16* xb; float* ssqx;
+    __device__ __forceinline__ void fused(pg8::f32x4 (&acc)[2][2][4][2], const pg8::Unit& u, int wr, int wc, int fr, int fq, PG8_LAS unsigned char* lds, int wid, int lane) const {
+        PG8_LAS float* Pl = (PG8_LAS float*)lds;
         const int col0 = u.pn * 256 + wc * 32 + 4 * fq;
 #pragma unroll
         for (int ai = 0; ai < 2; ++ai)
 #pragma unroll
             for (int m = 0; m < 4; ++m) {
-                const int r = u.pm * 256 + ai * 128 + wr * 64 + m * 16 + fr; const size_t off = (size_t)r * D_MODEL + col0;
+                const int rl = ai * 128 + wr * 64 + m * 16 + fr; const size_t off = (size_t)(u.pm * 256 + rl) * D_MODEL + col0;
+                float ss = 0.f;
 #pragma unroll
                 for (int bj = 0; bj < 2; ++bj)
 #pragma unroll
-                    for (int n = 0; n < 2; ++n) { const pg8::f32x4 bs = *(const pg8::f32x4*)(base + off + bj * 128 + n * 16); *(pg8::f32x4*)(out + off + bj * 128 + n * 16) = bs + acc[ai][bj][m][n]; }
+                    for (int n = 0; n < 2; ++n) {
+                        const pg8::f32x4 bs = *(const pg8::f32x4*)(base + off + bj * 128 + n * 16);
+                        const pg8::f32x4 v = bs + acc[ai][bj][m][n];
+                        *(pg8::f32x4*)(out + off + bj * 128 + n * 16) = v;
+                        ss += (v[0] * v[0] + v[1] * v[1]) + (v[2] * v[2] + v[3] * v[3]);
+                        u32x2 w; w.x = pg8::cvt_pk_bf16(v[0], v[1]); w.y = pg8::cvt_pk_bf16(v[2], v[3]);
+                        *(u32x2*)(xb + off + bj * 128 + n * 16) = w;
+                    }
+                ss = rows_sum4(ss);
+                if (fq == 0) Pl[rl * 4 + wc] = ss;
             }
+        asm volatile("s_waitcnt lgkmcnt(0)" ::: "memory"); __builtin_amdgcn_s_barrier(); asm volatile("" ::: "memory");
+        const int tid = wid * 64 + lane;
+        if (tid < 256) { const float p0 = Pl[tid * 4], p1 = Pl[tid * 4 + 1], p2 = Pl[tid * 4 + 2], p3 = Pl[tid * 4 + 3]; ssqx[(size_t)(u.pm * 256 + tid) * 8 + u.pn] = (p0 + p1) + (p2 + p3); }
     }
 };
 struct EpiGlu {
@@ -321,11 +342,18 @@
     return -1;
 }
 template <int MODE>
-__device__ __forceinline__ void transpose_item(const float* W, int K, int Nsrc, bf16* WT, float* scr, int kb, int nb, int lane) {
+__device__ __forceinline__ void transpose_item(const float* W, int K, int Nsrc, bf16* WT, float* scr, int kb, int nb, int lane, const float* kscale) {
     const int k0 = 64 * kb, n0 = 32 * nb;
     const int nsrc = (MODE == 1) ? win_src_col(n0 + (lane & 31)) : (n0 + (lane & 31));
-#pragma unroll 8
-    for (int i = 0; i < 32; ++i) { const int kk = 2 * i + (lane >> 5); scr[kk * 33 + (lane & 31)] = (nsrc >= 0) ? W[(size_t)(k0 + kk) * Nsrc + nsrc] : 0.f; }
+    float v[32];
+#pragma unroll
+    for (int i = 0; i < 32; ++i) { const int kk = 2 * i + (lane >> 5); v[i] = (nsrc >= 0) ? W[(size_t)(k0 + kk) * Nsrc + nsrc] : 0.f; }
+    if (MODE == 1) {
+#pragma unroll
+        for (int i = 0; i < 32; ++i) v[i] *= kscale[k0 + 2 * i + (lane >> 5)];
+    }
+#pragma unroll
+    for (int i = 0; i < 32; ++i) scr[(2 * i + (lane >> 5)) * 33 + (lane & 31)] = v[i];
     asm volatile("s_waitcnt lgkmcnt(0)" ::: "memory");
     const int c = lane & 7;
 #pragma unroll
@@ -361,36 +389,29 @@
     }
 }
 
-__device__ __forceinline__ void phase_rmsnorm_bf16(const float* X, const float* w, bf16* XB) {
+__device__ __forceinline__ void phase_cast_ssq(const float* X, bf16* XB, float* ssqx) {
     const int wave = otid() >> 6, lane = otid() & 63;
-    const int nw = blockDim.x >> 6;
-    for (int row = obid() * nw + wave; row < M_TOK; row += gridDim.x * nw) {
+    for (int row = obid() * 8 + wave; row < M_TOK; row += gridDim.x * 8) {
         const float4* xr = (const float4*)(X + (size_t)row * D_MODEL);
         float4 v[8]; float s = 0.f;
 #pragma unroll
         for (int j = 0; j < 8; ++j) { v[j] = xr[lane + 64 * j]; s += v[j].x * v[j].x + v[j].y * v[j].y + v[j].z * v[j].z + v[j].w * v[j].w; }
         s = wave_sum(s);
-        const float rs = 1.0f / sqrtf(s * (1.0f / D_MODEL) + EPS);
         u32x2* hr = (u32x2*)(XB + (size_t)row * D_MODEL);
 #pragma unroll
-        for (int j = 0; j < 8; ++j) { const float4 ww = ((const float4*)w)[lane + 64 * j];
-            u32x2 o; o.x = pk2(v[j].x * rs * ww.x, v[j].y * rs * ww.y); o.y = pk2(v[j].z * rs * ww.z, v[j].w * rs * ww.w); hr[lane + 64 * j] = o; }
-    }
-}
-__device__ __forceinline__ void phase_rmsnorm_f32(const float* X, const float* w, float* H) {
+        for (int j = 0; j < 8; ++j) { u32x2 o; o.x = pk2(v[j].x, v[j].y); o.y = pk2(v[j].z, v[j].w); hr[lane + 64 * j] = o; }
+        if (lane < 8) ssqx[(size_t)row * 8 + lane] = (lane == 0) ? s : 0.f;
+    }
+}
+__device__ __forceinline__ void phase_final_norm(float* X, const float* w, const float* ssqx) {
     const int wave = otid() >> 6, lane = otid() & 63;
-    const int nw = blockDim.x >> 6;
-    for (int row = obid() * nw + wave; row < M_TOK; row += gridDim.x * nw) {
-        const float4* xr = (const float4*)(X + (size_t)row * D_MODEL);
-        float4 v[8]; float s = 0.f;
-#pragma unroll
-        for (int j = 0; j < 8; ++j) { v[j] = xr[lane + 64 * j]; s += v[j].x * v[j].x + v[j].y * v[j].y + v[j].z * v[j].z + v[j].w * v[j].w; }
-        s = wave_sum(s);
-        const float rs = 1.0f / sqrtf(s * (1.0f / D_MODEL) + EPS);
-        float4* hr = (float4*)(H + (size_t)row * D_MODEL);
-#pragma unroll
-        for (int j = 0; j < 8; ++j) { const float4 ww = ((const float4*)w)[lane + 64 * j];
-            float4 o; o.x = v[j].x * rs * ww.x; o.y = v[j].y * rs * ww.y; o.z = v[j].z * rs * ww.z; o.w = v[j].w * rs * ww.w; hr[lane + 64 * j] = o; }
+    for (int row = obid() * 8 + wave; row < M_TOK; row += gridDim.x * 8) {
+        const float4 q0 = *(const float4*)(ssqx + (size_t)row * 8), q1 = *(const float4*)(ssqx + (size_t)row * 8 + 4);
+        const float rs = 1.0f / sqrtf(((q0.x + q0.y) + (q0.z + q0.w) + (q1.x + q1.y) + (q1.z + q1.w)) * (1.0f / D_MODEL) + EPS);
+        float4* xr = (float4*)(X + (size_t)row * D_MODEL);
+#pragma unroll
+        for (int j = 0; j < 8; ++j) { float4 v = xr[lane + 64 * j]; const float4 ww = ((const float4*)w)[lane + 64 * j];
+            v.x *= rs * ww.x; v.y *= rs * ww.y; v.z *= rs * ww.z; v.w *= rs * ww.w; xr[lane + 64 * j] = v; }
     }
 }
 
@@ -402,14 +423,14 @@
     constexpr int NIT = 2 * (I_IN + I_OUT + I_GLU);
     for (int it = gw; it < NIT; it += NGW) {
         int r = it; const int l = r / (I_IN + I_OUT + I_GLU); r -= l * (I_IN + I_OUT + I_GLU);
-        if (r < I_IN) { transpose_item<1>(a.in[2] + (size_t)l * D_MODEL * D_IN, 2048, D_IN, (bf16*)(a.ws + WS_WIN + l * WIN_L), scr, r / (PP / 32), r % (PP / 32), lane); continue; }
+        if (r < I_IN) { transpose_item<1>(a.in[2] + (size_t)l * D_MODEL * D_IN, 2048, D_IN, (bf16*)(a.ws + WS_WIN + l * WIN_L), scr, r / (PP / 32), r % (PP / 32), lane, a.in[1] + (size_t)l * D_MODEL); continue; }
         r -= I_IN;
-        if (r < I_OUT) { transpose_item<0>(a.in[20] + (size_t)l * D_MODEL * D_MODEL, 2048, 2048, (bf16*)(a.ws + WS_WOUT + l * WOUT_L), scr, r / 64, r % 64, lane); continue; }
+        if (r < I_OUT) { transpose_item<0>(a.in[20] + (size_t)l * D_MODEL * D_MODEL, 2048, 2048, (bf16*)(a.ws + WS_WOUT + l * WOUT_L), scr, r / 64, r % 64, lane, nullptr); continue; }
         r -= I_OUT;
-        transpose_item<0>(a.in[11] + (size_t)l * 512 * 512, 512, 512, (bf16*)(a.ws + WS_WGLU + l * WGLU_L), scr, r / 16, r % 16, lane);
+        transpose_item<0>(a.in[11] + (size_t)l * 512 * 512, 512, 512, (bf16*)(a.ws + WS_WGLU + l * WGLU_L), scr, r / 16, r % 16, lane, nullptr);
     }
     phase_s5_params(a);
-    phase_rmsnorm_bf16(a.in[0], a.in[1], (bf16*)(a.ws + WS_XB));
+    phase_cast_ssq(a.in[0], (bf16*)(a.ws + WS_XB), (float*)(a.ws + WS_SSQX));
 }
 
 typedef short bf16x8 __attribute__((ext_vector_type(8)));
@@ -424,9 +445,15 @@
     for (int i = 0; i < 16; ++i) z[i] = 0.f; return z; }
 
 template <bool OUT>
-__device__ __forceinline__ void s5_tile(const bf16* proj, bf16* yg, float* T, size_t row0, int g, int lane, const bf16x8 (&bb)[4], const bf16x8 (&ct)[4], float ar, float ai, float dd, float& xr, float& xi) {
+__device__ __forceinline__ void s5_tile(const bf16* proj, bf16* yg, float* T, size_t row0, int g, int lane, const bf16x8 uf, const bf16x8 (&bb)[4], const bf16x8 (&ct)[4], float ar, float ai, float dd, float& xr, float& xi) {
     const int r = lane & 31, hh = lane >> 5, cc = lane & 15, q4 = lane >> 4;
-    const bf16x8 uf = ld16(proj + (row0 + r) * PP + P_S5U + g * 16 + 8 * hh);
+    float ulv[2][4];
+    if (OUT) {
+#pragma unroll
+        for (int mt = 0; mt < 2; ++mt)
+#pragma unroll
+            for (int rg = 0; rg < 4; ++rg) ulv[mt][rg] = bf2f(proj[(row0 + mt * 16 + q4 * 4 + rg) * PP + P_S5U + g * 16 + cc]);
+    }
 #pragma unroll
     for (int nb = 0; nb < 4; ++nb) {
         const f32x16 acc = MFMA32(uf, bb[nb], zero16());
@@ -457,13 +484,19 @@
 #pragma unroll
             for (int rg = 0; rg < 4; ++rg) {
                 const size_t row = row0 + mt * 16 + q4 * 4 + rg;
-                const float ul = bf2f(proj[row * PP + P_S5U + g * 16 + cc]);
-                yg[row * 512 + g * 16 + cc] = (bf16)f2bf(gelu_tanh(y[rg] + dd * ul));
+                yg[row * 512 + g * 16 + cc] = (bf16)f2bf(gelu_tanh(y[rg] + dd * ulv[mt][rg]));
             }
         }
     }
     asm volatile("s_waitcnt lgkmcnt(0)" ::: "memory");
 }
+#define S5_UF(tile_) ld16(proj + (rowb + (tile_) * 32 + r) * PP + P_S5U + g * 16 + 8 * hh)
+#define S5_PASS(OUT_) do { bf16x8 ufA = S5_UF(0), ufB; \
+        _Pragma("unroll 1") for (int tile = 0; tile < 8; tile += 2) { \
+            ufB = S5_UF(tile + 1); asm volatile("" ::: "memory"); \
+            s5_tile<OUT_>(proj, yg, T, rowb + tile * 32, g, lane, ufA, bb, ct, ar, ai, dd, xr, xi); \
+            ufA = S5_UF((tile + 2 < 8) ? tile + 2 : tile); asm volatile("" ::: "memory"); \
+            s5_tile<OUT_>(proj, yg, T, rowb + (tile + 1) * 32, g, lane, ufB, bb, ct, ar, ai, dd, xr, xi); } } while (0)
 
 __device__ __forceinline__ void phase_s5(const Args& a, int l, float* smem) {
     const bf16* proj = (const bf16*)(a.ws + WS_PROJ);
@@ -487,8 +520,7 @@
         __syncthreads();
         float xr = 0.f, xi = 0.f;
         const size_t rowb = (size_t)b * SEQ + wave * 256;
-#pragma unroll 1
-        for (int tile = 0; tile < 8; ++tile) s5_tile<false>(proj, yg, T, rowb + tile * 32, g, lane, bb, ct, ar, ai, dd, xr, xi);
+        S5_PASS(false);
         segend[wave * 128 + lane] = xr; segend[wave * 128 + 64 + lane] = xi;
         __syncthreads();
         float pr = ar, pi = ai;
@@ -497,8 +529,7 @@
         float cr = 0.f, ci = 0.f;
         for (int w2 = 0; w2 < wave; ++w2) { const float sr = segend[w2 * 128 + lane], si = segend[w2 * 128 + 64 + lane]; const float t = pr * cr - pi * ci + sr; ci = pr * ci + pi * cr + si; cr = t; }
         xr = cr; xi = ci;
-#pragma unroll 1
-        for (int tile = 0; tile < 8; ++tile) s5_tile<true>(proj, yg, T, rowb + tile * 32, g, lane, bb, ct, ar, ai, dd, xr, xi);
+        S5_PASS(true);
     }
 }
 
@@ -520,7 +551,7 @@
         for (int k = 0; k < 2; ++k) {
             const int h = wave * 2 + k;
             const float dtv = softplusf_(side[(row0 + lane) * 32 + h] + a.in[15][l * 16 + h]);
-            float v = dtv * (-expf(a.in[16][l * 16 + h]));
+            float v = dtv * (-__expf(a.in[16][l * 16 + h]));
 #pragma unroll
             for (int o = 1; o < 64; o <<= 1) { const float t = __shfl_up(v, o); if (lane >= o) v += t; }
             dtl[lane * 16 + h] = dtv; csl[lane * 16 + h] = v;
@@ -533,19 +564,19 @@
         for (int k = 0; k < 4; ++k) { w0[k] = cw[k * 2048 + ch]; w1[k] = cw[k * 2048 + ch + 1]; }
         const float b0 = cb[ch], b1 = cb[ch + 1];
         const bf16* pcol = proj + P_XBC + ch;
-        float xa[11], xb[11];
-#pragma unroll
-        for (int i = 0; i < 3; ++i) {
+        unsigned raw[35];
+#pragma unroll
+        for (int i = 0; i < 35; ++i) {
             const int t = th * 32 - 3 + i;
-            unsigned v = 0u; if (c * 64 + t >= 0) v = *(const unsigned*)(pcol + (row0 + t) * PP);
-            xa[i] = __uint_as_float(v << 16); xb[i] = __uint_as_float(v & 0xffff0000u);
+            raw[i] = 0u; if (c * 64 + t >= 0) raw[i] = *(const unsigned*)(pcol + (row0 + t) * PP);
         }
         const int hx = ch >> 6;
-#pragma unroll 1
+#pragma unroll
         for (int grp = 0; grp < 4; ++grp) {
             const int t0 = th * 32 + grp * 8;
-#pragma unroll
-            for (int i = 0; i < 8; ++i) { const unsigned v = *(const unsigned*)(pcol + (row0 + t0 + i) * PP); xa[3 + i] = __uint_as_float(v << 16); xb[3 + i] = __uint_as_float(v & 0xffff0000u); }
+            float xa[11], xb[11];
+#pragma unroll
+            for (int i = 0; i < 11; ++i) { xa[i] = __uint_as_float(raw[grp * 8 + i] << 16); xb[i] = __uint_as_float(raw[grp * 8 + i] & 0xffff0000u); }
             float ya[8], yb[8];
 #pragma unroll
             for (int i = 0; i < 8; ++i) {
@@ -562,7 +593,7 @@
                 o.x = pk2(yb[0], yb[1]); o.y = pk2(yb[2], yb[3]); o.z = pk2(yb[4], yb[5]); o.w = pk2(yb[6], yb[7]); *(u32x4*)(d1 + 2048) = o;
                 float wg[8]; const float cend = csl[63 * 16 + hx];
 #pragma unroll
-                for (int i = 0; i < 8; ++i) wg[i] = dtl[(t0 + i) * 16 + hx] * expf(cend - csl[(t0 + i) * 16 + hx]);
+                for (int i = 0; i < 8; ++i) wg[i] = dtl[(t0 + i) * 16 + hx] * __expf(cend - csl[(t0 + i) * 16 + hx]);
                 o.x = pk2(ya[0] * wg[0], ya[1] * wg[1]); o.y = pk2(ya[2] * wg[2], ya[3] * wg[3]); o.z = pk2(ya[4] * wg[4], ya[5] * wg[5]); o.w = pk2(ya[6] * wg[6], ya[7] * wg[7]); *(u32x4*)d2 = o;
                 o.x = pk2(yb[0] * wg[0], yb[1] * wg[1]); o.y = pk2(yb[2] * wg[2], yb[3] * wg[3]); o.z = pk2(yb[4] * wg[4], yb[5] * wg[5]); o.w = pk2(yb[6] * wg[6], yb[7] * wg[7]); *(u32x4*)(d2 + 2048) = o;
             } else if (q == 2) {
@@ -570,8 +601,6 @@
                 u32x4 o; o.x = pk2(ya[0], ya[1]); o.y = pk2(ya[2], ya[3]); o.z = pk2(ya[4], ya[5]); o.w = pk2(ya[6], ya[7]); *(u32x4*)d1 = o;
                 o.x = pk2(yb[0], yb[1]); o.y = pk2(yb[2], yb[3]); o.z = pk2(yb[4], yb[5]); o.w = pk2(yb[6], yb[7]); *(u32x4*)(d1 + 2048) = o;
             }
-#pragma unroll
-            for (int i = 0; i < 3; ++i) { xa[i] = xa[8 + i]; xb[i] = xb[8 + i]; }
         }
     }
 }
@@ -608,18 +637,20 @@
     const float* CS = (const float*)(a.ws + WS_CS); bf16* CST = (bf16*)(a.ws + WS_CST);
     for (int e = obid() * 512 + otid(); e < 4 * 16 * 64 * 32; e += gridDim.x * 512) {
         const int b = e >> 15, h = (e >> 11) & 15, pn = e & 2047;
+        u32x2* ptr = (u32x2*)(CST + ((size_t)(b * 32 * 16 + h)) * 8192 + (size_t)pn * 4);
+        u32x2 v[32]; float dec[32];
+#pragma unroll
+        for (int c = 0; c < 32; ++c) v[c] = *(ptr + (size_t)c * 16 * 8192 / 4);
+#pragma unroll
+        for (int c = 0; c < 32; ++c) dec[c] = CS[((size_t)b * SEQ + c * 64 + 63) * 16 + h];
         float st0 = 0.f, st1 = 0.f, st2 = 0.f, st3 = 0.f;
-        u32x2* ptr = (u32x2*)(CST + ((size_t)(b * 32 * 16 + h)) * 8192 + (size_t)pn * 4);
-        u32x2 nxt = *ptr;
-#pragma unroll 1
+#pragma unroll
         for (int c = 0; c < 32; ++c) {
-            const u32x2 cur = nxt;
-            if (c + 1 < 32) nxt = *(ptr + (size_t)(c + 1) * 16 * 8192 / 4);
-            const float dec = expf(CS[((size_t)b * SEQ + c * 64 + 63) * 16 + h]);
+            const float d = __expf(dec[c]);
             u32x2 o; o.x = pk2(st0, st1); o.y = pk2(st2, st3);
             *(ptr + (size_t)c * 16 * 8192 / 4) = o;
-            st0 = fmaf(st0, dec, __uint_as_float(cur.x << 16)); st1 = fmaf(st1, dec, __uint_as_float(cur.x & 0xffff0000u));
-            st2 = fmaf(st2, dec, __uint_as_float(cur.y << 16)); st3 = fmaf(st3, dec, __uint_as_float(cur.y & 0xffff0000u));
+            st0 = fmaf(st0, d, __uint_as_float(v[c].x << 16)); st1 = fmaf(st1, d, __uint_as_float(v[c].x & 0xffff0000u));
+            st2 = fmaf(st2, d, __uint_as_float(v[c].y << 16)); st3 = fmaf(st3, d, __uint_as_float(v[c].y & 0xffff0000u));
         }
     }
 }
@@ -650,7 +681,7 @@
 #pragma unroll
                 for (int kk = 0; kk < 8; ++kk) { const bf16x8 pf = ld16(prevb + (pb * 32 + r) * 128 + kk * 16 + 8 * hh); yo[pb] = MFMA32(pf, cf[kk], yo[pb]); }
             const float csL = csl[lb * 32 + r];
-            const float eL = expf(csL);
+            const float eL = __expf(csL);
             f32x16 yd[2]; yd[0] = zero16(); yd[1] = zero16();
 #pragma unroll 1
             for (int sb = 0; sb <= lb; ++sb) {
@@ -659,7 +690,7 @@
                 for (int kk = 0; kk < 8; ++kk) { const bf16x8 bfm = ld16(XC + (row0 + sb * 32 + r) * 2048 + 1024 + g * 128 + kk * 16 + 8 * hh); gt = MFMA32(bfm, cf[kk], gt); }
                 const int lcol = lb * 32 + r;
 #pragma unroll
-                for (int rg = 0; rg < 16; ++rg) { const int sidx = sb * 32 + crow(rg, hh); const float v = gt[rg] * expf(fminf(csL - csl[sidx], 0.f)) * dtl[sidx]; gt[rg] = (sidx <= lcol) ? v : 0.f; }
+                for (int rg = 0; rg < 16; ++rg) { const int sidx = sb * 32 + crow(rg, hh); const float v = gt[rg] * __expf(fminf(csL - csl[sidx], 0.f)) * dtl[sidx]; gt[rg] = (sidx <= lcol) ? v : 0.f; }
 #pragma unroll
                 for (int s16 = 0; s16 < 2; ++s16) {
                     u32x4 sv; sv.x = pk2(gt[8 * s16 + 0], gt[8 * s16 + 1]); sv.y = pk2(gt[8 * s16 + 2], gt[8 * s16 + 3]); sv.z = pk2(gt[8 * s16 + 4], gt[8 * s16 + 5]); sv.w = pk2(gt[8 * s16 + 6], gt[8 * s16 + 7]);
@@ -1027,7 +1058,7 @@
         const float* xcur = (l == 0) ? a.in[0] : a.out;
         {
             pg8::Gemm g{XB, (const bf16*)(a.ws + WS_WIN + l * WIN_L), M_TOK, PP, D_MODEL}; pg8::StaticOrder S; S.init(M_TOK, PP, G, obid());
-            EpiProj E{PROJ, (float*)(a.ws + WS_SIDE), (bf16*)(a.ws + WS_VF), (bf16*)(a.ws + WS_KF), (bf16*)(a.ws + WS_IKF)};
+            EpiProj E{PROJ, (float*)(a.ws + WS_SIDE), (bf16*)(a.ws + WS_VF), (bf16*)(a.ws + WS_KF), (bf16*)(a.ws + WS_IKF), (const float*)(a.ws + WS_SSQX)};
             pg8::gemm_phase<EpiProj, pg8::StaticOrder, true, true>((LAS unsigned char*)lds, g, S, E);
         }
         xcd_barrier(bar);
@@ -1050,13 +1081,12 @@
         xcd_barrier(bar);
         {
             pg8::Gemm g{MIX, (const bf16*)(a.ws + WS_WOUT + l * WOUT_L), M_TOK, D_MODEL, D_MODEL}; pg8::StaticOrder S; S.init(M_TOK, D_MODEL, G, obid());
-            EpiOut E{xcur, a.out};
-            pg8::gemm_phase<EpiOut, pg8::StaticOrder, true, true>((LAS unsigned char*)lds, g, S, E);
+            EpiOutNorm E{xcur, a.out, XB, (float*)(a.ws + WS_SSQX)};
+            pg8::gemm_phase<EpiOutNorm, pg8::StaticOrder, false, true>((LAS unsigned char*)lds, g, S, E);
         }
         xcd_barrier(bar);
-        if (l + 1 < DEPTH) { phase_rmsnorm_bf16(a.out, a.in[1] + (size_t)(l + 1) * D_MODEL, XB); xcd_barrier(bar); }
-    }
-    phase_rmsnorm_f32(a.out, a.in[21], a.out);
+    }
+    phase_final_norm(a.out, a.in[21], (const float*)(a.ws + WS_SSQX));
 }
 
 extern "C" void kernel_launch(void* const* d_in, const int* in_sizes, int n_in, void* d_out, int out_size, void* d_ws, size_t ws_size, hipStream_t stream) {
```

New measurement: 1.217 ms. -11.2%, faster.
